# Performance work log

Measured on AMD Instinct MI355X. Metric: run time of the kernel, lower is better.

Reference implementation:

```python
"""Hybrid decoder trunk: DEPTH layers of [pre-RMSNorm -> parallel head groups (RetNet retention | NSA sparse attention | chunked gMLP spatial gating) -> one output projection -> residual] then [pre-RMSNorm -> SwiGLU FFN -> residual].

Inputs: x (BATCH, SEQ, D_MODEL) float32 plus per-layer parameters stacked on a leading DEPTH axis and one T5 relative-bias table (N_BUCKETS, N_NSA) shared by all layers.
Output: (BATCH, SEQ, D_MODEL).
All mixers are causal: position t reads positions <= t only.
"""
import math
import jax, jax.numpy as jnp
from jax import lax
import numpy as np

D_MODEL = 1024
BATCH = 2
SEQ = 8192
DEPTH = 2

HEAD_DIM = 64
N_RET = 6
N_NSA = 6
N_KV = 2
HPG = N_NSA // N_KV
N_GM = 4
GM_DIM = 64
RET_W = N_RET * HEAD_DIM
NSA_W = N_NSA * HEAD_DIM
GM_W = N_GM * GM_DIM
MIX_W = RET_W + NSA_W + GM_W
RET_CHUNK = 128
CMP_LEN = 32
CMP_STRIDE = 16
SEL_BLOCK = 64
N_SEL = 16
WINDOW = 512
Q_BLOCK = 128
GM_CHUNK = 128
N_BUCKETS = 32
MAX_DISTANCE = 128
ROPE_THETA = 10000.0
D_FF = -(-8 * D_MODEL // (3 * 256)) * 256
SPLIT_SIZES = (RET_W, RET_W, RET_W, RET_W, NSA_W, 3 * 2 * N_KV * HEAD_DIM, 3 * N_NSA, 2 * GM_W)
IN_W = sum(SPLIT_SIZES)
EPS = 1e-6
BIG = 1e9
NEG = -1e30


def rms_norm(x, gain=None):
    xf = x.astype(jnp.float32)
    y = xf * lax.rsqrt(jnp.mean(xf * xf, axis=-1, keepdims=True) + EPS)
    if gain is not None:
        y = y * gain.astype(jnp.float32)
    return y.astype(x.dtype)


def rope(x, pos):
    half = x.shape[-1] // 2
    inv = ROPE_THETA ** (-jnp.arange(half, dtype=jnp.float32) / half)
    ang = pos.astype(jnp.float32)[:, None] * inv[None, :]
    cos = jnp.cos(ang)[None, :, None, :]
    sin = jnp.sin(ang)[None, :, None, :]
    x1 = x[..., :half].astype(jnp.float32)
    x2 = x[..., half:].astype(jnp.float32)
    return jnp.concatenate([x1 * cos - x2 * sin, x2 * cos + x1 * sin], axis=-1).astype(x.dtype)


def t5_bucket(dist):
    n = jnp.maximum(dist, 0)
    max_exact = N_BUCKETS // 2
    nf = jnp.maximum(n, 1).astype(jnp.float32)
    large = max_exact + (jnp.log(nf / max_exact) / math.log(MAX_DISTANCE / max_exact)
                         * (N_BUCKETS - max_exact)).astype(jnp.int32)
    large = jnp.minimum(large, N_BUCKETS - 1)
    return jnp.where(n < max_exact, n, large)


def masked_softmax(logits, mask):
    s = jnp.where(mask, logits.astype(jnp.float32), NEG)
    return jax.nn.softmax(s, axis=-1) * mask


def retention(q, k, v, g):
    """RetNet multi-scale retention, chunkwise-recurrent form. q,k,v,g: (B,T,H,d) -> (B,T,H*d)."""
    B, T, H, d = q.shape
    C = RET_CHUNK
    nc = T // C
    f32 = jnp.float32
    to_chunks = lambda a: a.astype(f32).reshape(B, nc, C, H, d).transpose(0, 3, 1, 2, 4)
    qc, kc, vc = to_chunks(q), to_chunks(k * d ** -0.5), to_chunks(v)
    log_gamma = jnp.log(1.0 - 2.0 ** (-5.0 - jnp.arange(H, dtype=f32)))
    idx = jnp.arange(C, dtype=f32)
    diff = idx[:, None] - idx[None, :]
    decay = jnp.where(diff >= 0, jnp.exp(jnp.maximum(diff, 0.0)[None] * log_gamma[:, None, None]), 0.0)
    scores = jnp.einsum('bhcnd,bhcmd->bhcnm', qc, kc) * decay[:, None]
    inner = jnp.einsum('bhcnm,bhcme->bhcne', scores, vc)
    zeta = jnp.exp((C - 1 - idx)[None, :] * log_gamma[:, None])
    xi = jnp.exp((idx + 1)[None, :] * log_gamma[:, None])
    chunk_decay = jnp.exp(C * log_gamma)

    def step(R, kv):
        kt, vt = kv
        R_new = chunk_decay[None, :, None, None] * R + jnp.einsum('bhmd,bhme->bhde', kt * zeta[None, :, :, None], vt)
        return R_new, R

    R0 = jnp.zeros((B, H, d, d), f32)
    _, R_prev = lax.scan(step, R0, (kc.transpose(2, 0, 1, 3, 4), vc.transpose(2, 0, 1, 3, 4)))
    cross = jnp.einsum('bhcnd,cbhde->bhcne', qc, R_prev) * xi[None, :, None, :, None]
    o = (inner + cross).transpose(0, 2, 3, 1, 4).reshape(B, T, H, d)
    o = rms_norm(o) * jax.nn.silu(g.astype(f32))
    return o.reshape(B, T, H * d).astype(q.dtype)


def nsa(q, kv, gates, q_gain, k_gain, cmp_pe, cmp_w1, cmp_w2, rel_bias):
    """Native sparse attention. q (B,T,N_NSA,d); kv (B,T,3,2,N_KV,d) [branch, k/v]; gates (B,T,N_NSA,3)."""
    B, T, _, d = q.shape
    out_dtype = q.dtype
    q = rms_norm(q, q_gain) * d ** -0.5
    q = q.reshape(B, T, N_KV, HPG, d).transpose(0, 2, 3, 1, 4)
    kv = kv.transpose(2, 3, 0, 4, 1, 5)

    n_cmp = (T - CMP_LEN) // CMP_STRIDE + 1
    blk_idx = np.arange(n_cmp)[:, None] * CMP_STRIDE + np.arange(CMP_LEN)[None, :]

    def compress(a, j):
        blocks = a[:, :, blk_idx] + cmp_pe[j]
        flat = blocks.reshape(B, N_KV, n_cmp, CMP_LEN * d)
        return jax.nn.gelu(flat @ cmp_w1[j]) @ cmp_w2[j]

    k_cmp = rms_norm(compress(kv[0, 0], 0), k_gain[0])
    v_cmp = compress(kv[0, 1], 1)
    cmp_end = jnp.asarray(blk_idx[:, -1], jnp.int32)

    n_slc = T // SEL_BLOCK
    n_sel = min(N_SEL, n_slc)
    k_sel = rms_norm(kv[1, 0], k_gain[1]).reshape(B, N_KV, n_slc, SEL_BLOCK, d)
    v_sel = kv[1, 1].reshape(B, N_KV, n_slc, SEL_BLOCK, d)
    cs = np.arange(n_cmp)[:, None] * CMP_STRIDE
    ss = np.arange(n_slc)[None, :] * SEL_BLOCK
    overlap = np.clip(np.minimum(cs + CMP_LEN, ss + SEL_BLOCK) - np.maximum(cs, ss), 0, None) // CMP_STRIDE
    overlap = jnp.asarray(overlap, jnp.float32)

    pad = ((0, 0), (0, 0), (WINDOW, 0), (0, 0))
    k_win = jnp.pad(rms_norm(kv[2, 0], k_gain[2]), pad)
    v_win = jnp.pad(kv[2, 1], pad)

    gates_t = jax.nn.sigmoid(gates.astype(jnp.float32)).reshape(B, T, N_KV, HPG, 3).transpose(0, 2, 3, 1, 4)
    bias_tab = rel_bias.reshape(N_BUCKETS, N_KV, HPG)
    bi = jnp.arange(B)[:, None, None, None]
    gi = jnp.arange(N_KV)[None, :, None, None]
    K_SEL = n_sel * SEL_BLOCK

    def block(i):
        q0 = i * Q_BLOCK
        qb = lax.dynamic_slice_in_dim(q, q0, Q_BLOCK, axis=3)
        t = q0 + jnp.arange(Q_BLOCK, dtype=jnp.int32)

        dist_c = t[:, None] - cmp_end[None, :]
        bias_c = bias_tab[t5_bucket(dist_c)].transpose(2, 3, 0, 1)
        s_c = jnp.einsum('bghqd,bgnd->bghqn', qb, k_cmp) + bias_c
        p_c = masked_softmax(s_c, dist_c >= 0)
        o_c = jnp.einsum('bghqn,bgnd->bghqd', p_c, v_cmp)

        imp = jnp.einsum('bghqn,nj->bgqj', p_c, overlap)
        cur = (t // SEL_BLOCK)[:, None]
        j = jnp.arange(n_slc)[None, :]
        imp = jnp.where((j == 0) | (j == cur) | (j == cur - 1), BIG, imp)
        imp = jnp.where(j > cur, -BIG, imp)
        _, sel = lax.top_k(imp, n_sel)
        ks = k_sel[bi, gi, sel].reshape(B, N_KV, Q_BLOCK, K_SEL, d)
        vs = v_sel[bi, gi, sel].reshape(B, N_KV, Q_BLOCK, K_SEL, d)
        pos = sel[..., None] * SEL_BLOCK + jnp.arange(SEL_BLOCK, dtype=jnp.int32)
        dist_s = (t[None, None, :, None, None] - pos).reshape(B, N_KV, Q_BLOCK, K_SEL)
        bias_s = bias_tab[t5_bucket(dist_s), gi].transpose(0, 1, 4, 2, 3)
        s_s = jnp.einsum('bghqd,bgqkd->bghqk', qb, ks) + bias_s
        p_s = masked_softmax(s_s, (dist_s >= 0)[:, :, None])
        o_s = jnp.einsum('bghqk,bgqkd->bghqd', p_s, vs)

        kw = lax.dynamic_slice_in_dim(k_win, q0, WINDOW + Q_BLOCK, axis=2)
        vw = lax.dynamic_slice_in_dim(v_win, q0, WINDOW + Q_BLOCK, axis=2)
        s_pos = q0 - WINDOW + jnp.arange(WINDOW + Q_BLOCK, dtype=jnp.int32)
        dist_w = t[:, None] - s_pos[None, :]
        mask_w = (dist_w >= 0) & (dist_w < WINDOW) & (s_pos[None, :] >= 0)
        bias_w = bias_tab[t5_bucket(dist_w)].transpose(2, 3, 0, 1)
        s_w = jnp.einsum('bghqd,bgkd->bghqk', qb, kw) + bias_w
        p_w = masked_softmax(s_w, mask_w)
        o_w = jnp.einsum('bghqk,bgkd->bghqd', p_w, vw)

        g = lax.dynamic_slice_in_dim(gates_t, q0, Q_BLOCK, axis=3)
        return g[..., 0:1] * o_c + g[..., 1:2] * o_s + g[..., 2:3] * o_w

    out = lax.map(block, jnp.arange(T // Q_BLOCK, dtype=jnp.int32))
    return out.transpose(1, 0, 4, 2, 3, 5).reshape(B, T, N_NSA * d).astype(out_dtype)


def spatial_gating(z, ws, b):
    """Chunked causal gMLP spatial gating. z (B,T,2*GM_W) -> (B,T,GM_W)."""
    B, T, _ = z.shape
    nch = T // GM_CHUNK
    z = jax.nn.gelu(z)
    u, v = jnp.split(z, 2, axis=-1)
    v = rms_norm(v.reshape(B, nch, GM_CHUNK, N_GM, GM_DIM))
    causal = jnp.tril(jnp.ones((GM_CHUNK, GM_CHUNK), ws.dtype))
    sv = jnp.einsum('gts,bcsgd->bctgd', ws * causal, v) + b.T[None, None, :, :, None]
    return (u.reshape(B, nch, GM_CHUNK, N_GM, GM_DIM) * sv).reshape(B, T, GM_W)


def setup_inputs(seed: int = 0) -> dict:
    key = jax.random.key(seed)
    ks = jax.random.split(key, 16)
    f32 = jnp.float32
    nrm = lambda k, shape, scale: jax.random.normal(k, shape, f32) * scale
    return {
        "x": nrm(ks[0], (BATCH, SEQ, D_MODEL), 1.0),
        "attn_norm": 1.0 + nrm(ks[1], (DEPTH, D_MODEL), 0.02),
        "w_in": nrm(ks[2], (DEPTH, D_MODEL, IN_W), D_MODEL ** -0.5),
        "w_out": nrm(ks[3], (DEPTH, MIX_W, D_MODEL), MIX_W ** -0.5),
        "nsa_q_gain": 1.0 + nrm(ks[4], (DEPTH, HEAD_DIM), 0.02),
        "nsa_k_gain": 1.0 + nrm(ks[5], (DEPTH, 3, HEAD_DIM), 0.02),
        "cmp_pe": nrm(ks[6], (DEPTH, 2, CMP_LEN, HEAD_DIM), 0.1),
        "cmp_w1": nrm(ks[7], (DEPTH, 2, CMP_LEN * HEAD_DIM, HEAD_DIM), (CMP_LEN * HEAD_DIM) ** -0.5),
        "cmp_w2": nrm(ks[8], (DEPTH, 2, HEAD_DIM, HEAD_DIM), HEAD_DIM ** -0.5),
        "gm_ws": nrm(ks[9], (DEPTH, N_GM, GM_CHUNK, GM_CHUNK), GM_CHUNK ** -0.5),
        "gm_b": 1.0 + nrm(ks[10], (DEPTH, N_GM, GM_CHUNK), 0.02),
        "ffn_norm": 1.0 + nrm(ks[11], (DEPTH, D_MODEL), 0.02),
        "w_gate_up": nrm(ks[12], (DEPTH, D_MODEL, 2 * D_FF), D_MODEL ** -0.5),
        "w_down": nrm(ks[13], (DEPTH, D_FF, D_MODEL), D_FF ** -0.5),
        "rel_bias": nrm(ks[14], (N_BUCKETS, N_NSA), 0.5),
    }


def reference(x, attn_norm, w_in, w_out, nsa_q_gain, nsa_k_gain, cmp_pe, cmp_w1, cmp_w2,
              gm_ws, gm_b, ffn_norm, w_gate_up, w_down, rel_bias):
    B, T, _ = x.shape
    pos = jnp.arange(T, dtype=jnp.int32)
    split_points = [int(s) for s in np.cumsum(SPLIT_SIZES)[:-1]]
    for l in range(DEPTH):
        h = rms_norm(x, attn_norm[l])
        proj = h @ w_in[l]
        r_q, r_k, r_v, r_g, n_q, n_kv, n_g, gm_z = jnp.split(proj, split_points, axis=-1)
        hs = (B, T, N_RET, HEAD_DIM)
        ret_o = retention(rope(r_q.reshape(hs), pos), rope(r_k.reshape(hs), pos),
                          r_v.reshape(hs), r_g.reshape(hs))
        nsa_o = nsa(n_q.reshape(B, T, N_NSA, HEAD_DIM),
                    n_kv.reshape(B, T, 3, 2, N_KV, HEAD_DIM),
                    n_g.reshape(B, T, N_NSA, 3),
                    nsa_q_gain[l], nsa_k_gain[l], cmp_pe[l], cmp_w1[l], cmp_w2[l], rel_bias)
        gm_o = spatial_gating(gm_z, gm_ws[l], gm_b[l])
        mix = jnp.concatenate([ret_o, nsa_o.astype(ret_o.dtype), gm_o.astype(ret_o.dtype)], axis=-1)
        x = x + (mix @ w_out[l]).astype(x.dtype)
        h = rms_norm(x, ffn_norm[l])
        gate, up = jnp.split(h @ w_gate_up[l], 2, axis=-1)
        x = x + ((jax.nn.silu(gate) * up) @ w_down[l]).astype(x.dtype)
    return x
```

## Files before the change

kernel.hip:

```cpp
#include <hip/hip_runtime.h>
#include <hip/hip_cooperative_groups.h>
#include <stdint.h>
#include <stdio.h>
namespace cg = cooperative_groups;
namespace pg8 {
#define PG8_LAS __attribute__((address_space(3)))
typedef unsigned short bf16_t;
typedef short bf16x8 __attribute__((ext_vector_type(8)));
typedef float f32x4 __attribute__((ext_vector_type(4)));
typedef unsigned u32x4 __attribute__((ext_vector_type(4)));
constexpr int BM = 256, BK = 64, HALF = 128, HTB = HALF * BK * 2  , STAGE_BYTES = 8 * HTB, NXCD = 8, WGM = 8;

__host__ __device__ __forceinline__ int lds_byte(int r, int c) { const int st = (r >> 4) * 2 + (c >> 5), rr = r & 15, cc = c & 31, ob = rr * 64 + cc * 2; return st * 1024 + (ob ^ (((ob >> 9) & 1) << 5)); }
__host__ __device__ __forceinline__ void stage_rc(int b, int& R, int& C) { const int st = b / 1024, sb = b % 1024, swz = sb ^ (((sb >> 9) & 1) << 5); R = (st >> 1) * 16 + swz / 64; C = (st & 1) * 32 + (swz % 64) / 2; }
__host__ __device__ __forceinline__ int perm32(int rho) { const int n = rho >> 4, i = rho & 15; return 8 * (i >> 2) + 4 * n + (i & 3); }

struct Unit { int pm, pn; };
struct Gemm { const bf16_t* A; const bf16_t* Bt; int M, N, K; };

struct StaticOrder {
    int nM, nN, nwg, G, c;
    __host__ __device__ void init(int M, int N, int G_, int c_) { nM = M / BM; nN = N / BM; nwg = nM * nN; G = G_; c = c_; }
    __host__ __device__ bool next(int i, Unit& u) const {
        const long L = (long)i * G + c; if (L >= nwg) return false;
        int wgid = (int)L; { const int q = nwg / NXCD, r = nwg % NXCD, xcd = wgid % NXCD, off = wgid / NXCD; wgid = (xcd < r ? xcd * (q + 1) : r * (q + 1) + (xcd - r) * q) + off; }
        const int nig = WGM * nN, gid = wgid / nig, fm = gid * WGM, gsz = (nM - fm) < WGM ? (nM - fm) : WGM;
        u.pm = fm + ((wgid % nig) % gsz); u.pn = (wgid % nig) / gsz; return true;
    }
    __device__ __forceinline__ void a_ready(const Unit&) const {}
    __device__ __forceinline__ void done(const Unit&) const {}
};

struct OneUnit {
    int pm, pn; bool have;
    __host__ __device__ bool next(int i, Unit& u) const { if (i > 0 || !have) return false; u.pm = pm; u.pn = pn; return true; }
    __device__ __forceinline__ void a_ready(const Unit&) const {}
    __device__ __forceinline__ void done(const Unit&) const {}
};
__device__ __forceinline__ unsigned cvt_pk_bf16(float lo, float hi) { unsigned r; asm volatile("v_cvt_pk_bf16_f32 %0, %1, %2" : "=v"(r) : "v"(lo), "v"(hi)); return r; }
typedef float f32x2 __attribute__((ext_vector_type(2)));
template <class Epi, class Sched, bool ALIGN_EPI = false, bool SP2 = false>
__device__ __forceinline__ void gemm_phase(PG8_LAS unsigned char* lds, const Gemm g, const Sched& S, const Epi& E, const int tid) {
    const int wid = __builtin_amdgcn_readfirstlane(tid >> 6), lane = tid & 63, wr = wid >> 2, wc = wid & 3, fr = lane & 15, fq = lane >> 4;
    const int K = g.K, nt = K / BK;
    unsigned voffA[2], voffB[2];
#pragma unroll
    for (int i = 0; i < 2; ++i) { int R, C; stage_rc(tid * 16 + i * 8192, R, C); const int Rb = Epi::PERM ? ((R & ~31) + perm32(R & 31)) : R;
        voffA[i] = (unsigned)(R * K + C) * 2u; voffB[i] = (unsigned)(Rb * K + C) * 2u; }
    const size_t kstep = (size_t)(BK * 2);
    const size_t hstep = (size_t)HALF * K * 2;
    const size_t tstep = 2 * hstep;
    const unsigned ldsw = (unsigned)wid * 1024u;
    const int aoff = lds_byte(wr * 64 + fr, fq * 8), boff = lds_byte(wc * 32 + fr, fq * 8);
#define PG8_SA(b, h) (((b) * 2 + (h)) * HTB)
#define PG8_SB(b, h) ((4 + (b) * 2 + (h)) * HTB)
#define PG8_STAGE(bufoff, gbase, voff) do { _Pragma("unroll") for (int _i = 0; _i < 2; ++_i) \
        __builtin_amdgcn_global_load_lds((const unsigned*)((const char*)(gbase) + (voff)[_i]), (PG8_LAS unsigned*)(lds + (bufoff) + ldsw + _i * 8192), 16, 0, 0); } while (0)
#define PG8_LDA(dst, b, h) do { _Pragma("unroll") for (int m = 0; m < 4; ++m) _Pragma("unroll") for (int k = 0; k < 2; ++k) dst[m][k] = *(const PG8_LAS bf16x8*)(lds + PG8_SA(b, h) + aoff + m * 2048 + k * 1024); } while (0)
#define PG8_LDB(dst, b, h) do { _Pragma("unroll") for (int n = 0; n < 2; ++n) _Pragma("unroll") for (int k = 0; k < 2; ++k) dst[n][k] = *(const PG8_LAS bf16x8*)(lds + PG8_SB(b, h) + boff + n * 2048 + k * 1024); } while (0)
#define PG8_MMA(ai, bj, At, Bt) do { __builtin_amdgcn_s_setprio(1); _Pragma("unroll") for (int m = 0; m < 4; ++m) _Pragma("unroll") for (int n = 0; n < 2; ++n) _Pragma("unroll") for (int k = 0; k < 2; ++k) \
        acc[ai][bj][m][n] = __builtin_amdgcn_mfma_f32_16x16x32_bf16(Bt[n][k], At[m][k], acc[ai][bj][m][n], 0, 0, 0); __builtin_amdgcn_s_setprio(0); } while (0)
#define PG8_WAIT_V(n) asm volatile("s_waitcnt vmcnt(" #n ")" ::: "memory")
#define PG8_WAIT_L(n) asm volatile("s_waitcnt lgkmcnt(" #n ")" ::: "memory")
#define PG8_BAR __builtin_amdgcn_s_barrier()
#define PG8_SCHED __builtin_amdgcn_sched_barrier(0)
    Unit cur, nxt; int ui = 0;
    if (!S.next(0, cur)) return;
    f32x4 acc[2][2][4][2];
#pragma unroll
    for (int a = 0; a < 2; ++a)
#pragma unroll
        for (int b = 0; b < 2; ++b)
#pragma unroll
            for (int m = 0; m < 4; ++m)
#pragma unroll
                for (int n = 0; n < 2; ++n) acc[a][b][m][n] = (f32x4){0.f, 0.f, 0.f, 0.f};
    bf16x8 At[4][2], B0[2][2], B1[2][2];
    const char* cA = (const char*)g.A + (size_t)cur.pm * tstep; const char* cB = (const char*)g.Bt + (size_t)cur.pn * tstep;
    S.a_ready(cur);
    if constexpr (SP2) {
        PG8_STAGE(PG8_SB(0, 0), cB, voffB); PG8_STAGE(PG8_SB(0, 1), cB + hstep, voffB); PG8_STAGE(PG8_SA(0, 0), cA, voffA); PG8_STAGE(PG8_SA(0, 1), cA + hstep, voffA);
        if (wr == 1) PG8_BAR;
        PG8_WAIT_V(2); PG8_BAR;
        PG8_STAGE(PG8_SB(1, 0), cB + kstep, voffB); PG8_STAGE(PG8_SA(1, 0), cA + kstep, voffA); PG8_STAGE(PG8_SB(1, 1), cB + hstep + kstep, voffB);
        PG8_WAIT_V(6); PG8_BAR;
    } else {
        PG8_STAGE(PG8_SB(0, 0), cB, voffB); PG8_STAGE(PG8_SA(0, 0), cA, voffA); PG8_STAGE(PG8_SB(0, 1), cB + hstep, voffB); PG8_STAGE(PG8_SA(0, 1), cA + hstep, voffA);
        if (wr == 1) PG8_BAR;
        PG8_WAIT_V(4); PG8_BAR;
        PG8_STAGE(PG8_SB(1, 0), cB + kstep, voffB); PG8_STAGE(PG8_SA(1, 0), cA + kstep, voffA); PG8_STAGE(PG8_SB(1, 1), cB + hstep + kstep, voffB);
        PG8_WAIT_V(6); PG8_BAR;
    }
    for (;;) {
        const bool has_next = S.next(ui + 1, nxt);
        const char* nA = has_next ? (const char*)g.A + (size_t)nxt.pm * tstep : cA; const char* nB = has_next ? (const char*)g.Bt + (size_t)nxt.pn * tstep : cB;
        for (int t = 0; t < nt; t += 2) {
            const bool last = (t == nt - 2);
            const char* a1 = cA + (size_t)(t + 1) * kstep;
            const char* a2 = last ? nA : cA + (size_t)(t + 2) * kstep; const char* b2 = last ? nB : cB + (size_t)(t + 2) * kstep;
            const char* a3 = a2 + kstep; const char* b3 = b2 + kstep;
            if (last && has_next) S.a_ready(nxt);
            if constexpr (SP2) {
            PG8_LDB(B0, 0, 0); PG8_LDB(B1, 0, 1); PG8_SCHED; PG8_LDA(At, 0, 0); PG8_STAGE(PG8_SA(1, 1), a1 + hstep, voffA);
            PG8_WAIT_V(8); PG8_WAIT_L(0); PG8_BAR; PG8_MMA(0, 0, At, B0); PG8_MMA(0, 1, At, B1); PG8_BAR; PG8_SCHED;
            PG8_LDA(At, 0, 1); PG8_STAGE(PG8_SB(0, 0), b2, voffB); PG8_STAGE(PG8_SB(0, 1), b2 + hstep, voffB); PG8_STAGE(PG8_SA(0, 0), a2, voffA);
            PG8_WAIT_V(8); PG8_WAIT_L(0); PG8_BAR; PG8_MMA(1, 0, At, B0); PG8_MMA(1, 1, At, B1); PG8_BAR; PG8_SCHED;
            PG8_LDB(B0, 1, 0); PG8_LDB(B1, 1, 1); PG8_SCHED; PG8_LDA(At, 1, 0); PG8_STAGE(PG8_SA(0, 1), a2 + hstep, voffA);
            PG8_WAIT_V(8); PG8_WAIT_L(0); PG8_BAR; PG8_MMA(0, 0, At, B0); PG8_MMA(0, 1, At, B1); PG8_BAR; PG8_SCHED;
            PG8_LDA(At, 1, 1); PG8_STAGE(PG8_SB(1, 0), b3, voffB); PG8_STAGE(PG8_SB(1, 1), b3 + hstep, voffB); PG8_STAGE(PG8_SA(1, 0), a3, voffA);
            PG8_WAIT_V(8); PG8_WAIT_L(0); PG8_BAR; PG8_MMA(1, 0, At, B0); PG8_MMA(1, 1, At, B1); PG8_BAR; PG8_SCHED;
            } else {
            PG8_LDB(B0, 0, 0); PG8_SCHED; PG8_LDA(At, 0, 0); PG8_STAGE(PG8_SA(1, 1), a1 + hstep, voffA);
            PG8_WAIT_L(8); PG8_BAR; PG8_WAIT_L(0); PG8_MMA(0, 0, At, B0); PG8_BAR; PG8_SCHED;
            PG8_LDB(B1, 0, 1); PG8_STAGE(PG8_SB(0, 0), b2, voffB);
            PG8_BAR; PG8_WAIT_L(0); PG8_MMA(0, 1, At, B1); PG8_BAR;
            PG8_LDA(At, 0, 1); PG8_STAGE(PG8_SA(0, 0), a2, voffA);
            PG8_BAR; PG8_WAIT_L(0); PG8_MMA(1, 0, At, B0); PG8_BAR; PG8_SCHED;
            PG8_STAGE(PG8_SB(0, 1), b2 + hstep, voffB);
            PG8_WAIT_V(6); PG8_BAR; PG8_MMA(1, 1, At, B1); PG8_BAR;
            PG8_LDB(B0, 1, 0); PG8_SCHED; PG8_LDA(At, 1, 0); PG8_STAGE(PG8_SA(0, 1), a2 + hstep, voffA);
            PG8_WAIT_L(8); PG8_BAR; PG8_WAIT_L(0); PG8_MMA(0, 0, At, B0); PG8_BAR; PG8_SCHED;
            PG8_LDB(B1, 1, 1); PG8_STAGE(PG8_SB(1, 0), b3, voffB);
            PG8_BAR; PG8_WAIT_L(0); PG8_MMA(0, 1, At, B1); PG8_BAR;
            PG8_LDA(At, 1, 1); PG8_STAGE(PG8_SA(1, 0), a3, voffA);
            PG8_BAR; PG8_WAIT_L(0); PG8_MMA(1, 0, At, B0); PG8_BAR; PG8_SCHED;
            PG8_STAGE(PG8_SB(1, 1), b3 + hstep, voffB);
            PG8_WAIT_V(6); PG8_BAR; PG8_MMA(1, 1, At, B1); PG8_BAR;
            }
        }
        if constexpr (ALIGN_EPI) { if (wr == 0) PG8_BAR; }
        if constexpr (!Epi::AFTER_DRAIN) { E(acc, cur, wr, wc, fr, fq); S.done(cur); }
        if (!has_next) break;
#pragma unroll
        for (int a = 0; a < 2; ++a)
#pragma unroll
            for (int b = 0; b < 2; ++b)
#pragma unroll
                for (int m = 0; m < 4; ++m)
#pragma unroll
                    for (int n = 0; n < 2; ++n) acc[a][b][m][n] = (f32x4){0.f, 0.f, 0.f, 0.f};
        cur = nxt; cA = nA; cB = nB; ++ui;
        if constexpr (ALIGN_EPI) { if (wr == 1) PG8_BAR; }
    }
    PG8_WAIT_V(0);
    if constexpr (!ALIGN_EPI) { if (wr == 0) PG8_BAR; }
    PG8_BAR;
    if constexpr (Epi::AFTER_DRAIN) { E.fused(acc, cur, wr, wc, fr, fq, lds, wid, lane); S.done(cur); }
#undef PG8_SA
#undef PG8_SB
#undef PG8_STAGE
#undef PG8_LDA
#undef PG8_LDB
#undef PG8_MMA
#undef PG8_WAIT_V
#undef PG8_WAIT_L
#undef PG8_BAR
#undef PG8_SCHED
}
}

#ifndef PG8_SP2
#define PG8_SP2 true
#endif
#ifndef PG8_ALIGN
#define PG8_ALIGN true
#endif

typedef unsigned short bf16_t;
typedef float f32x4 __attribute__((ext_vector_type(4)));
typedef unsigned u32x4 __attribute__((ext_vector_type(4)));
#define LAS __attribute__((address_space(3)))

#define T_ 8192
#define M_ 16384
#define D_ 1024
#define INW 3218
#define NPROJ 3328
#define DFF 2816
#define EPS 1e-6f
#define NTHR 512

struct Cx { int tid, bid, G, wv; };
__device__ __forceinline__ int lane_id() { int l; asm volatile("v_mbcnt_lo_u32_b32 %0, -1, 0\n\tv_mbcnt_hi_u32_b32 %0, -1, %0" : "=v"(l)); return l; }
struct P {
  const float *x, *attn_norm, *w_in, *w_out, *q_gain, *k_gain, *cmp_pe, *cmp_w1, *cmp_w2, *gm_ws, *gm_b, *ffn_norm, *w_gu, *w_down, *rel_bias;
  float* out; unsigned char* ws;
};

constexpr size_t MiB = 1u << 20;
constexpr size_t OFF_HB = 0;
constexpr size_t OFF_ACT = 0;
constexpr size_t OFF_MIX = 100 * MiB;
constexpr size_t OFF_GATES = 132 * MiB;
constexpr size_t OFF_KC = 134 * MiB;
constexpr size_t OFF_VC = 134 * MiB + 512 * 1024;
constexpr size_t OFF_RS = 135 * MiB;
constexpr size_t OFF_ROPE = 148 * MiB;
constexpr size_t OFF_WIN = 152 * MiB;
constexpr size_t OFF_WO = 165 * MiB;
constexpr size_t OFF_WGU = 169 * MiB;
constexpr size_t OFF_WD = 191 * MiB;
constexpr size_t OFF_XB = 204 * MiB;
constexpr size_t OFF_SSQ = 236 * MiB;
constexpr size_t OFF_SELQ = 237 * MiB;
constexpr size_t OFF_CTR = 238 * MiB;
constexpr size_t OFF_BAR = 238 * MiB + 65536;
constexpr size_t OFF_RT = 239 * MiB;
constexpr size_t OFF_W1T = 245 * MiB;
constexpr size_t OFF_C1 = 246 * MiB;
constexpr size_t OFF_WSB = 246 * MiB + 65536;
constexpr size_t OFF_BTAB = 247 * MiB;

constexpr int LDS_BYTES = 147456;

__device__ __forceinline__ float bf2f(bf16_t v) { return __uint_as_float(((unsigned)v) << 16); }
__device__ __forceinline__ bf16_t f2bf(float f) { unsigned u = __float_as_uint(f); u += 0x7fffu + ((u >> 16) & 1u); return (bf16_t)(u >> 16); }
__device__ __forceinline__ unsigned pk2(float lo, float hi) { unsigned r; asm("v_cvt_pk_bf16_f32 %0, %1, %2" : "=v"(r) : "v"(lo), "v"(hi)); return r; }
__device__ __forceinline__ float gelu_tanh(float x) { const float y = -2.3022082f * (x + 0.044715f * x * x * x); return x * __builtin_amdgcn_rcpf(1.f + __builtin_amdgcn_exp2f(y)); }
__device__ __forceinline__ float sigmoidf(float x) { return __builtin_amdgcn_rcpf(1.f + __builtin_amdgcn_exp2f(-1.4426950408889634f * x)); }
#define rsqrtf(x) __builtin_amdgcn_rsqf(x)
__device__ __forceinline__ float wave_sum(float v) {
#pragma unroll
  for (int o = 1; o < 64; o <<= 1) v += __shfl_xor(v, o);
  return v;
}
__device__ __forceinline__ float wave_max(float v) {
#pragma unroll
  for (int o = 1; o < 64; o <<= 1) v = fmaxf(v, __shfl_xor(v, o));
  return v;
}
__device__ __forceinline__ int t5_bucket(int n) {
  if (n < 16) return n;
  int b = 16;
  b += (n >= 19); b += (n >= 21); b += (n >= 24); b += (n >= 27); b += (n >= 31); b += (n >= 35); b += (n >= 40); b += (n >= 46);
  b += (n >= 52); b += (n >= 59); b += (n >= 67); b += (n >= 77); b += (n >= 87); b += (n >= 99); b += (n >= 113);
  return b;
}
#define WSYNC() do { __builtin_amdgcn_fence(__ATOMIC_RELEASE, "wavefront"); __builtin_amdgcn_wave_barrier(); __builtin_amdgcn_fence(__ATOMIC_ACQUIRE, "wavefront"); } while (0)

__device__ __forceinline__ int proj_col0(int g) { return (g < 42) ? 64 * g : 2706 + 64 * (g - 42); }
__device__ __forceinline__ float row_rstd(const float* ssq, int row, int fq) {
  const f32x4 s = *(const f32x4*)(ssq + (size_t)row * 16 + 4 * fq);
  float t = (s[0] + s[1]) + (s[2] + s[3]);
  t += __shfl_xor(t, 16); t += __shfl_xor(t, 32);
  return rsqrtf(t * (1.f / D_) + EPS);
}
struct EpiProj {
  static constexpr bool PERM = true, AFTER_DRAIN = false;
  const float* ssq; bf16_t* HB; float* gates; const float2* rope; const float* q_gain; const float* k_gain;
  __device__ __forceinline__ void operator()(const f32x4 (&acc)[2][2][4][2], const pg8::Unit& u, int wr, int wc, int fr, int fq) const {
    const int gidx = u.pn * 4 + wc;
    if (gidx > 50) return;
    int type; float sc = 1.f; const float* gn = nullptr;
    float dec_l2 = 0.f;
    if (gidx < 12) { type = 0; sc = (gidx >= 6) ? 0.125f : 1.f; const float lg2 = log2f(1.f - exp2f(-5.f - (float)(gidx % 6))); dec_l2 = (gidx >= 6) ? -lg2 : lg2; }
    else if (gidx < 24) type = 1;
    else if (gidx < 30) { type = 2; gn = q_gain; sc = 0.125f * 1.4426950408889634f; }
    else if (gidx == 34 || gidx == 35) { type = 2; gn = k_gain + 64; }
    else if (gidx == 38 || gidx == 39) { type = 2; gn = k_gain + 128; }
    else if (gidx < 42) type = 1;
    else if (gidx < 46) type = 3;
    else if (gidx < 50) type = 4;
    else type = 5;
    float gv[2][8];
#pragma unroll
    for (int bj = 0; bj < 2; ++bj)
#pragma unroll
      for (int i = 0; i < 8; ++i) gv[bj][i] = (type == 2) ? gn[32 * bj + 8 * fq + i] * sc : 1.f;
#pragma unroll
    for (int ai = 0; ai < 2; ++ai)
#pragma unroll
      for (int m = 0; m < 4; ++m) {
        const int row = u.pm * 256 + ai * 128 + wr * 64 + m * 16 + fr;
        const float rstd = row_rstd(ssq, row, fq);
        float v[2][8];
#pragma unroll
        for (int bj = 0; bj < 2; ++bj)
#pragma unroll
          for (int n = 0; n < 2; ++n)
#pragma unroll
            for (int e = 0; e < 4; ++e) v[bj][4 * n + e] = acc[ai][bj][m][n][e] * rstd;
        if (type == 0) {
          const float2* tb = rope + (size_t)(row & (T_ - 1)) * 32 + 8 * fq;
          const float scr = sc * exp2f((float)(row & 127) * dec_l2);
#pragma unroll
          for (int i = 0; i < 8; ++i) { const float2 cs = tb[i]; const float x1 = v[0][i], x2 = v[1][i]; v[0][i] = (x1 * cs.x - x2 * cs.y) * scr; v[1][i] = (x2 * cs.x + x1 * cs.y) * scr; }
        }
        if (type == 3 || type == 4) {
#pragma unroll
          for (int bj = 0; bj < 2; ++bj)
#pragma unroll
            for (int i = 0; i < 8; ++i) v[bj][i] = gelu_tanh(v[bj][i]);
        }
        if (type == 2 || type == 4) {
          float ss = 0.f;
#pragma unroll
          for (int bj = 0; bj < 2; ++bj)
#pragma unroll
            for (int i = 0; i < 8; ++i) ss += v[bj][i] * v[bj][i];
          ss += __shfl_xor(ss, 16); ss += __shfl_xor(ss, 32);
          const float rs = rsqrtf(ss * (1.f / 64.f) + EPS);
#pragma unroll
          for (int bj = 0; bj < 2; ++bj)
#pragma unroll
            for (int i = 0; i < 8; ++i) v[bj][i] = v[bj][i] * rs * gv[bj][i];
        }
        if (type == 5) {
          float* gp = gates + (size_t)row * 24 + 8 * fq;
#pragma unroll
          for (int i = 0; i < 8; ++i) if (8 * fq + i < 18) gp[i] = sigmoidf(v[0][i]);
        } else {
          bf16_t* dst = HB + ((size_t)gidx * M_ + row) * 64 + 8 * fq;
#pragma unroll
          for (int bj = 0; bj < 2; ++bj) { u32x4 w; w.x = pk2(v[bj][0], v[bj][1]); w.y = pk2(v[bj][2], v[bj][3]); w.z = pk2(v[bj][4], v[bj][5]); w.w = pk2(v[bj][6], v[bj][7]); *(u32x4*)(dst + 32 * bj) = w; }
        }
      }
  }
};
struct EpiRes {
  static constexpr bool PERM = true, AFTER_DRAIN = false;
  const float* xin32; float* xout32; bf16_t* xb; float* ssq;
  __device__ __forceinline__ void operator()(const f32x4 (&acc)[2][2][4][2], const pg8::Unit& u, int wr, int wc, int fr, int fq) const {
#pragma unroll
    for (int ai = 0; ai < 2; ++ai)
#pragma unroll
      for (int m = 0; m < 4; ++m) {
        const int row = u.pm * 256 + ai * 128 + wr * 64 + m * 16 + fr;
        float ss = 0.f;
#pragma unroll
        for (int bj = 0; bj < 2; ++bj) {
          const size_t o = (size_t)row * D_ + u.pn * 256 + bj * 128 + wc * 32 + 8 * fq;
          f32x4 x0, x1;
          if (xin32) { x0 = *(const f32x4*)(xin32 + o); x1 = *(const f32x4*)(xin32 + o + 4); }
          else { const u32x4 w = *(const u32x4*)(xb + o); x0 = (f32x4){__uint_as_float(w.x << 16), __uint_as_float(w.x & 0xffff0000u), __uint_as_float(w.y << 16), __uint_as_float(w.y & 0xffff0000u)};
                 x1 = (f32x4){__uint_as_float(w.z << 16), __uint_as_float(w.z & 0xffff0000u), __uint_as_float(w.w << 16), __uint_as_float(w.w & 0xffff0000u)}; }
          const f32x4 y0 = x0 + acc[ai][bj][m][0], y1 = x1 + acc[ai][bj][m][1];
          if (xout32) { *(f32x4*)(xout32 + o) = y0; *(f32x4*)(xout32 + o + 4) = y1; }
          else { u32x4 w; w.x = pk2(y0[0], y0[1]); w.y = pk2(y0[2], y0[3]); w.z = pk2(y1[0], y1[1]); w.w = pk2(y1[2], y1[3]); *(u32x4*)(xb + o) = w;
            ss += (y0[0] * y0[0] + y0[1] * y0[1]) + (y0[2] * y0[2] + y0[3] * y0[3]) + (y1[0] * y1[0] + y1[1] * y1[1]) + (y1[2] * y1[2] + y1[3] * y1[3]); }
        }
        if (!xout32) { ss += __shfl_xor(ss, 16); ss += __shfl_xor(ss, 32);
          if (fq == 0) ssq[(size_t)row * 16 + u.pn * 4 + wc] = ss; }
      }
  }
};
struct EpiGU {
  static constexpr bool PERM = true, AFTER_DRAIN = false;
  const float* ssq; bf16_t* act;
  __device__ __forceinline__ void operator()(const f32x4 (&acc)[2][2][4][2], const pg8::Unit& u, int wr, int wc, int fr, int fq) const {
#pragma unroll
    for (int ai = 0; ai < 2; ++ai)
#pragma unroll
      for (int m = 0; m < 4; ++m) {
        const int row = u.pm * 256 + ai * 128 + wr * 64 + m * 16 + fr;
        const float rstd = row_rstd(ssq, row, fq);
        float a[8];
#pragma unroll
        for (int n = 0; n < 2; ++n)
#pragma unroll
          for (int e = 0; e < 4; ++e) { const float g = acc[ai][0][m][n][e] * rstd, up = acc[ai][1][m][n][e] * rstd; a[4 * n + e] = g * sigmoidf(g) * up; }
        u32x4 w; w.x = pk2(a[0], a[1]); w.y = pk2(a[2], a[3]); w.z = pk2(a[4], a[5]); w.w = pk2(a[6], a[7]);
        *(u32x4*)(act + (size_t)row * DFF + u.pn * 128 + wc * 32 + 8 * fq) = w;
      }
  }
};

__device__ __forceinline__ void transpose_item(const float* W, int K, int ldw, const float* gain, bf16_t* WT, int v0, int src0, int nvalid, int k0, LAS float* scr, int lane) {
  const int col = lane & 31;
  float wv[32];
#pragma unroll
  for (int i = 0; i < 32; ++i) { const int kk = 2 * i + (lane >> 5); wv[i] = (col < nvalid) ? W[(size_t)(k0 + kk) * ldw + src0 + col] : 0.f; }
#pragma unroll
  for (int i = 0; i < 32; ++i) { const int kk = 2 * i + (lane >> 5); scr[kk * 33 + col] = gain ? wv[i] * gain[k0 + kk] : wv[i]; }
  asm volatile("s_waitcnt lgkmcnt(0)" ::: "memory");
  const int c = lane & 7;
#pragma unroll
  for (int j = 0; j < 4; ++j) { const int n = (lane >> 3) + 8 * j; const LAS float* s = scr + (8 * c) * 33 + n;
    u32x4 o; o.x = pk2(s[0 * 33], s[1 * 33]); o.y = pk2(s[2 * 33], s[3 * 33]); o.z = pk2(s[4 * 33], s[5 * 33]); o.w = pk2(s[6 * 33], s[7 * 33]);
    *(u32x4*)(WT + (size_t)(v0 + n) * K + k0 + 8 * c) = o; }
  asm volatile("s_waitcnt lgkmcnt(0)" ::: "memory");
}
__device__ __forceinline__ void convert_weights(const P& p, LAS unsigned char* lds, int wave, int lane, int gw, int NGW, int it0, int it1) {
  LAS float* scr = (LAS float*)(lds + wave * 16384);
  for (int it = it0 + gw; it < it1; it += NGW) {
    const int layer = it / 6400; int r = it % 6400;
    if (r < 1664) {
      const int vb = r >> 4, kb = r & 15, v0 = vb * 32, pn = v0 >> 8, bj = (v0 >> 7) & 1, wc = (v0 >> 5) & 3, g = pn * 4 + wc;
      int src0 = 0, nvalid = 32;
      if (g < 50) src0 = proj_col0(g) + 32 * bj; else if (g == 50 && bj == 0) { src0 = 2688; nvalid = 18; } else nvalid = 0;
      transpose_item(p.w_in + (size_t)layer * D_ * INW, D_, INW, p.attn_norm + layer * D_, (bf16_t*)(p.ws + OFF_WIN) + (size_t)layer * NPROJ * D_, v0, src0, nvalid, kb * 64, scr, lane);
      continue;
    }
    r -= 1664;
    if (r < 512) { const int vb = r >> 4, kb = r & 15;
      transpose_item(p.w_out + (size_t)layer * D_ * D_, D_, D_, nullptr, (bf16_t*)(p.ws + OFF_WO) + (size_t)layer * D_ * D_, vb * 32, vb * 32, 32, kb * 64, scr, lane); continue; }
    r -= 512;
    if (r < 2816) { const int vb = r >> 4, kb = r & 15, v0 = vb * 32, pn = v0 >> 8, bj = (v0 >> 7) & 1, c0 = v0 & 127;
      transpose_item(p.w_gu + (size_t)layer * D_ * 2 * DFF, D_, 2 * DFF, p.ffn_norm + layer * D_, (bf16_t*)(p.ws + OFF_WGU) + (size_t)layer * 2 * DFF * D_, v0, bj * DFF + 128 * pn + c0, 32, kb * 64, scr, lane); continue; }
    r -= 2816;
    { const int vb = r / 44, kb = r % 44;
      transpose_item(p.w_down + (size_t)layer * DFF * D_, DFF, D_, nullptr, (bf16_t*)(p.ws + OFF_WD) + (size_t)layer * D_ * DFF, vb * 32, vb * 32, 32, kb * 64, scr, lane); }
  }
}
__device__ __forceinline__ void ph_prologue(const Cx& cx, const P& p, LAS unsigned char* lds) {
  const int tid = cx.tid, lane = tid & 63, wave = tid >> 6;
  LAS float* scr = (LAS float*)(lds + wave * 16384);
  const int gw = cx.bid * 8 + wave, NGW = cx.G * 8;
  convert_weights(p, lds, wave, lane, gw, NGW, 0, 1664);
  bf16_t* XB = (bf16_t*)(p.ws + OFF_XB); float* ssq = (float*)(p.ws + OFF_SSQ);
  for (int r = gw; r < M_; r += 2 * NGW) {
    const int r2 = r + NGW;
    const f32x4* xa = (const f32x4*)(p.x + (size_t)r * D_); const f32x4* xb2 = (const f32x4*)(p.x + (size_t)((r2 < M_) ? r2 : r) * D_);
    f32x4 va[4], vb[4];
#pragma unroll
    for (int j = 0; j < 4; ++j) { va[j] = xa[lane + 64 * j]; vb[j] = xb2[lane + 64 * j]; }
    float sa = 0.f, sb = 0.f;
#pragma unroll
    for (int j = 0; j < 4; ++j) { sa += (va[j][0] * va[j][0] + va[j][1] * va[j][1]) + (va[j][2] * va[j][2] + va[j][3] * va[j][3]); sb += (vb[j][0] * vb[j][0] + vb[j][1] * vb[j][1]) + (vb[j][2] * vb[j][2] + vb[j][3] * vb[j][3]);
      *(uint2*)(XB + (size_t)r * D_ + (lane + 64 * j) * 4) = make_uint2(pk2(va[j][0], va[j][1]), pk2(va[j][2], va[j][3]));
      if (r2 < M_) *(uint2*)(XB + (size_t)r2 * D_ + (lane + 64 * j) * 4) = make_uint2(pk2(vb[j][0], vb[j][1]), pk2(vb[j][2], vb[j][3])); }
    sa = wave_sum(sa); sb = wave_sum(sb);
    if (lane < 16) { ssq[(size_t)r * 16 + lane] = (lane == 0) ? sa : 0.f; if (r2 < M_) ssq[(size_t)r2 * 16 + lane] = (lane == 0) ? sb : 0.f; }
  }
  if (cx.bid == 0 && tid < 128) ((unsigned*)(p.ws + OFF_CTR))[tid] = 0u;
  for (int it = gw; it < 256; it += NGW) { const int mj = it >> 6, vb = (it >> 5) & 1, kb = it & 31;
    transpose_item(p.cmp_w1 + (size_t)mj * 2048 * 64, 2048, 64, nullptr, (bf16_t*)(p.ws + OFF_W1T) + (size_t)mj * 64 * 2048, vb * 32, vb * 32, 32, kb * 64, scr, lane); }
  for (int it = gw; it < 256; it += NGW) { const int mj = it >> 6, f = it & 63; const float* w1 = p.cmp_w1 + (size_t)mj * 2048 * 64 + f; const float* pe = p.cmp_pe + (size_t)mj * 2048;
    float a = 0.f; for (int i = lane; i < 2048; i += 64) a += pe[i] * w1[(size_t)i * 64];
    a = wave_sum(a); if (lane == 0) ((float*)(p.ws + OFF_C1))[it] = a; }
  for (int i = cx.bid * NTHR + tid; i < 6 * 768; i += cx.G * NTHR) { const int hd = i / 768, k = i % 768; float v = 0.f;
    if (k < 115) v = (k == 0) ? -1e30f : p.rel_bias[t5_bucket(k - 1) * 6 + hd] * 1.4426950408889634f;
    else if (k >= 128 && k < 642) { const int kk = k - 128; v = (kk == 0 || kk == 513) ? -1e30f : p.rel_bias[t5_bucket(kk - 1) * 6 + hd] * 1.4426950408889634f; }
    ((float*)(p.ws + OFF_BTAB))[i] = v; }
  for (int i = cx.bid * NTHR + tid; i < 2 * 4 * 128 * 128; i += cx.G * NTHR) { const int tt = (i >> 7) & 127, ss = i & 127; ((bf16_t*)(p.ws + OFF_WSB))[i] = (ss <= tt) ? f2bf(p.gm_ws[i]) : (bf16_t)0; }
  float2* tab = (float2*)(p.ws + OFF_ROPE);
  for (int i = cx.bid * NTHR + tid; i < T_ * 32; i += cx.G * NTHR) {
    const int t = i >> 5, k = i & 31;
    const float inv = powf(10000.0f, -(float)k / 32.0f);
    const float ang = (float)t * inv;
    tab[i] = make_float2(cosf(ang), sinf(ang));
  }
}
namespace att {
using bf16x8 = __attribute__((ext_vector_type(8))) short;
using s16x4 = __attribute__((ext_vector_type(4))) short;
using f32x16 = __attribute__((ext_vector_type(16))) float;
constexpr int NW = 8, QBLK = 32, QB = 256, KVBLK = 64;
constexpr int SLOTB = 8192, LDS_K = 0, LDS_V = 3 * SLOTB, LDS_WS = 6 * SLOTB, LDS_OST = LDS_WS + NW * 256, LDS_TAB = LDS_OST + NW * 8192, LDS_SELW = LDS_TAB + 2304, LDS_END = LDS_SELW + NW * 512;
static_assert(LDS_END <= 131072, "attention LDS");
constexpr float NEGBIG = -1e30f;
#define SBAR() __builtin_amdgcn_sched_barrier(0)
#define PIN(x) asm volatile("" : "+v"(x))
#define MFMA(a, b, c) __builtin_amdgcn_mfma_f32_32x32x16_bf16(a, b, c, 0, 0, 0)
#define WAIT_BAR(N) asm volatile("s_waitcnt vmcnt(" #N ") lgkmcnt(0)\n\ts_barrier" ::: "memory")
__device__ __forceinline__ int crow(int r, int hi) { return (r & 3) + 8 * (r >> 2) + 4 * hi; }
__device__ __forceinline__ unsigned cvtpk(float lo, float hi) { unsigned r; asm("v_cvt_pk_bf16_f32 %0, %1, %2" : "=v"(r) : "v"(lo), "v"(hi)); return r; }
__device__ __forceinline__ void glds16(const void* g, unsigned lds_base) {
  unsigned sv; asm volatile("s_mov_b32 %0, m0\n\ts_mov_b32 m0, %2\n\ts_nop 0\n\tglobal_load_lds_dwordx4 %1, off\n\ts_mov_b32 m0, %0" : "=&s"(sv) : "v"(g), "s"(lds_base) : "memory"); }
typedef __attribute__((address_space(3))) const char* lds_cptr;
typedef short v4i16_t __attribute__((ext_vector_type(4)));
__device__ __forceinline__ void kload2(bf16x8* kf, lds_cptr kp, int d0) { kf[2 * d0] = *(const __attribute__((address_space(3))) bf16x8*)(kp + d0 * 2048); kf[2 * d0 + 1] = *(const __attribute__((address_space(3))) bf16x8*)(kp + d0 * 2048 + 512); }
__device__ __forceinline__ s16x4 vtr(lds_cptr p) { return __builtin_bit_cast(s16x4, __builtin_amdgcn_ds_read_tr16_b64_v4i16((__attribute__((address_space(3))) v4i16_t*)p)); }
#define MX3(a, b, c) __builtin_fmaxf(__builtin_fmaxf((a), (b)), (c))
__device__ __forceinline__ float rowmax(const f32x16& p0, const f32x16& p1) {
  float a = MX3(p0[0], p0[1], p1[0]), b = MX3(p0[2], p0[3], p1[1]); a = MX3(a, p1[2], p1[3]);
#pragma unroll
  for (int r = 4; r < 16; r += 4) { a = MX3(a, p0[r], p0[r + 1]); b = MX3(b, p0[r + 2], p0[r + 3]); a = MX3(a, p1[r], p1[r + 1]); b = MX3(b, p1[r + 2], p1[r + 3]); }
  float m = __builtin_fmaxf(a, b); auto rr = __builtin_amdgcn_permlane32_swap(__float_as_uint(m), __float_as_uint(m), false, false);
  return __builtin_fmaxf(__uint_as_float(rr[0]), __uint_as_float(rr[1])); }
template <int S, int IMAX>
__device__ __forceinline__ void bias_hook(f32x16& p0, f32x16& p1, int dl, const __attribute__((address_space(3))) float* tab) {
#pragma unroll
  for (int r = 0; r < 16; ++r) { const int c = (r & 3) + 8 * (r >> 2); const int d0 = dl - S * c, d1 = d0 - 32 * S;
    p0[r] += tab[1 + min(max(d0, -1), IMAX)]; p1[r] += tab[1 + min(max(d1, -1), IMAX)]; } }

template <int MODE>
__device__ __forceinline__ void nsa_pass(const int tid, const bf16_t* Qrows, const bf16_t* __restrict__ Kt0, const bf16_t* __restrict__ Vt0, const int NT, const int dq, const float b31,
                                         const float* gate, char* lds, const bool first) {
  constexpr int S = (MODE == 2) ? 16 : 1, IMAX = (MODE == 1) ? 512 : 113; constexpr float REF = 8.f;
  const int lane = tid & 63, r32 = lane & 31, hi = lane >> 5; const int wid = __builtin_amdgcn_readfirstlane(tid >> 6);
  const bf16_t* Qw = Qrows + (size_t)(wid * QBLK) * 64;
  const unsigned lds0 = (unsigned)(uintptr_t)lds; float* wsf = (float*)(lds + LDS_WS) + wid * 64;
  const __attribute__((address_space(3))) float* tab = (const __attribute__((address_space(3))) float*)(uintptr_t)(lds0 + LDS_TAB);
  const __attribute__((address_space(3))) unsigned* selw = (const __attribute__((address_space(3))) unsigned*)(uintptr_t)(lds0 + LDS_SELW + wid * 512);
  const bf16_t* ksrc = Kt0 + (size_t)lane * 64 + wid * 8;
  const bf16_t* vsrc = Vt0 + (size_t)(16 * (wid & 3) + (lane >> 2)) * 64 + (wid >> 2) * 32 + (lane & 3) * 8;
  const unsigned kdst = lds0 + LDS_K + wid * 1024, vdst = lds0 + LDS_V + wid * 1024;
#define DMA_K(t, slot) glds16(ksrc + (size_t)(t) * KVBLK * 64, (unsigned)__builtin_amdgcn_readfirstlane(kdst + (slot)))
#define DMA_V(t, slot) glds16(vsrc + (size_t)(t) * KVBLK * 64, (unsigned)__builtin_amdgcn_readfirstlane(vdst + (slot)))
  const lds_cptr vp0 = (lds_cptr)(uintptr_t)lds0 + LDS_V + ((lane >> 4) & 1) * 32 + (lane & 3) * 8 + (4 * hi + ((lane & 15) >> 2)) * 64;
  const lds_cptr kp0 = (lds_cptr)(uintptr_t)lds0 + LDS_K + hi * 1024 + r32 * 16;
  DMA_K(0, 0); DMA_V(0, 0); DMA_K(1, SLOTB);
  bf16x8 qr[4];
#pragma unroll
  for (int d0 = 0; d0 < 4; ++d0) qr[d0] = *reinterpret_cast<const bf16x8*>(&Qw[(size_t)r32 * 64 + d0 * 16 + hi * 8]);
  float l_reg = 0.f; f32x16 o[2]; o[0] = f32x16{}; o[1] = f32x16{};
  f32x16 zero16 = f32x16{}; PIN(zero16);
  const int qrel = wid * QBLK + r32;
  const int dlq = dq + qrel - S * 4 * hi;
  f32x16 pA0, pA1, pB0, pB1; bf16x8 kf[8]; s16x4 vlo[8], vhi[8]; u32x4 pw0, pw1, pw2, pw3;
  int sl_prev = 0, sl_cur = 0, sl_next = SLOTB;
#define ROT() do { sl_prev = sl_cur; sl_cur = sl_next; sl_next = (sl_next == 2 * SLOTB) ? 0 : sl_next + SLOTB; } while (0)
#define EX(v) __builtin_amdgcn_exp2f((v) + nmh)
#define SELBIT(t) ((MODE == 0) ? (((selw[(t)] >> r32) & 1u) != 0u) : true)
  DMA_K(2, 2 * SLOTB);
  WAIT_BAR(3);
  _Pragma("unroll") for (int d0 = 0; d0 < 4; ++d0) kload2(kf, kp0, d0);
  pA0 = MFMA(kf[0], qr[0], zero16); pA1 = MFMA(kf[1], qr[0], zero16); pA0 = MFMA(kf[2], qr[1], pA0); pA1 = MFMA(kf[3], qr[1], pA1);
  pA0 = MFMA(kf[4], qr[2], pA0); pA1 = MFMA(kf[5], qr[2], pA1); pA0 = MFMA(kf[6], qr[3], pA0); pA1 = MFMA(kf[7], qr[3], pA1);
  { const bool band0 = (MODE != 0) || (NT < 8);
    if (band0) bias_hook<S, IMAX>(pA0, pA1, dlq, tab);
    const float bc = band0 ? 0.f : b31; const bool sb = SELBIT(0);
    const float nmh = sb ? bc - REF : NEGBIG;
#pragma unroll
    for (int r = 0; r < 16; ++r) { pA0[r] = EX(pA0[r]); pA1[r] = EX(pA1[r]); } }
  WAIT_BAR(0);
  DMA_K(3, 0); DMA_V(1, SLOTB); ROT();
  _Pragma("unroll") for (int d0 = 0; d0 < 4; ++d0) kload2(kf, kp0 + sl_cur, d0);
  WAIT_BAR(2);
#define PKW(P, i) cvtpk(P[i], P[i + 1])
#define PAF(k) __builtin_bit_cast(bf16x8, pw##k)
#define VFR(i) (bf16x8){vlo[i][0], vlo[i][1], vlo[i][2], vlo[i][3], vhi[i][0], vhi[i][1], vhi[i][2], vhi[i][3]}
#define VRD(i) do { vlo[i] = vtr(vp_ + (((i) >> 2) * 4096 + ((i) & 3) * 1024)); vhi[i] = vtr(vp_ + (((i) >> 2) * 4096 + ((i) & 3) * 1024 + 512)); } while (0)
#define KRD(G, d0) do { if (G) { kload2(kf, kp0 + sl_next, d0); SBAR(); } } while (0)
#define GAPA(MF, a0, a1, a2, a3, W0, W1, PW) do { MF; sacc += a0; sacc += a1; sacc += a2; sacc += a3; W0; W1; PIN(PW); PIN(sacc); SBAR(); } while (0)
#define GAPB(MF, X, i) do { MF; X[i] = EX(X[i]); X[i + 1] = EX(X[i + 1]); X[i + 2] = EX(X[i + 2]); X[i + 3] = EX(X[i + 3]); PIN(X); SBAR(); } while (0)
#define STEP(C0, C1, P0, P1, t, MASK, GK, GV, GL) do { SBAR(); \
    const lds_cptr vp_ = vp0 + sl_prev; \
    VRD(0); SBAR(); float sacc = P0[0] + P0[1]; \
                    GAPA(C0 = MFMA(kf[0], qr[0], zero16), P0[2], P0[3], P0[4], P0[5],     pw0[0] = PKW(P0, 0),  pw0[1] = PKW(P0, 2),  pw0); \
    VRD(4); SBAR(); GAPA(C1 = MFMA(kf[1], qr[0], zero16), P0[6], P0[7], P0[8], P0[9],     pw0[2] = PKW(P0, 4),  pw0[3] = PKW(P0, 6),  pw0); \
    VRD(1); SBAR(); GAPA(C0 = MFMA(kf[2], qr[1], C0),    P0[10], P0[11], P0[12], P0[13], pw1[0] = PKW(P0, 8),  pw1[1] = PKW(P0, 10), pw1); \
    VRD(5); SBAR(); GAPA(C1 = MFMA(kf[3], qr[1], C1),    P0[14], P0[15], P1[0], P1[1],   pw1[2] = PKW(P0, 12), pw1[3] = PKW(P0, 14), pw1); \
    VRD(2); SBAR(); GAPA(C0 = MFMA(kf[4], qr[2], C0),    P1[2], P1[3], P1[4], P1[5],     pw2[0] = PKW(P1, 0),  pw2[1] = PKW(P1, 2),  pw2); \
    VRD(6); SBAR(); GAPA(C1 = MFMA(kf[5], qr[2], C1),    P1[6], P1[7], P1[8], P1[9],     pw2[2] = PKW(P1, 4),  pw2[3] = PKW(P1, 6),  pw2); \
    VRD(3); SBAR(); GAPA(C0 = MFMA(kf[6], qr[3], C0),    P1[10], P1[11], P1[12], P1[13], pw3[0] = PKW(P1, 8),  pw3[1] = PKW(P1, 10), pw3); \
    VRD(7); SBAR(); GAPA(C1 = MFMA(kf[7], qr[3], C1),    P1[14], P1[15], 0.f, 0.f,       pw3[2] = PKW(P1, 12), pw3[3] = PKW(P1, 14), pw3); \
    l_reg += sacc; \
    if (GK) DMA_K((t) + 3, sl_cur); if (GV) DMA_V((t) + 1, sl_next); \
    if (MASK) bias_hook<S, IMAX>(C0, C1, dlq - S * 64 * (t), tab); \
    const float bc_ = (MASK) ? 0.f : b31; const bool sb_ = SELBIT(t); \
    const float nmh = sb_ ? bc_ - REF : NEGBIG; SBAR(); \
    GAPB(o[0] = MFMA(PAF(0), VFR(0), o[0]), C0, 0);              GAPB(o[1] = MFMA(PAF(0), VFR(4), o[1]), C0, 4); \
    KRD(GL, 0); GAPB(o[0] = MFMA(PAF(1), VFR(1), o[0]), C0, 8);  KRD(GL, 1); GAPB(o[1] = MFMA(PAF(1), VFR(5), o[1]), C0, 12); \
    KRD(GL, 2); GAPB(o[0] = MFMA(PAF(2), VFR(2), o[0]), C1, 0);  KRD(GL, 3); GAPB(o[1] = MFMA(PAF(2), VFR(6), o[1]), C1, 4); \
    GAPB(o[0] = MFMA(PAF(3), VFR(3), o[0]), C1, 8);              GAPB(o[1] = MFMA(PAF(3), VFR(7), o[1]), C1, 12); \
    } while (0)
  int t = 1;
  if (MODE == 0) {
    for (; t + 7 < NT; t += 2) {
      STEP(pB0, pB1, pA0, pA1, t, false, true, true, true);     WAIT_BAR(2); ROT();
      STEP(pA0, pA1, pB0, pB1, t + 1, false, true, true, true); WAIT_BAR(2); ROT();
    }
  }
#define ENDW(tt) do { if ((tt) + 3 < NT) { WAIT_BAR(2); } else if ((tt) + 2 < NT) { WAIT_BAR(1); } else { WAIT_BAR(0); } } while (0)
  for (; t + 1 < NT; t += 2) {
    STEP(pB0, pB1, pA0, pA1, t, true, (t + 3 < NT), (t + 1 < NT), (t + 1 < NT));         ENDW(t);     ROT();
    STEP(pA0, pA1, pB0, pB1, t + 1, true, (t + 4 < NT), (t + 2 < NT), (t + 2 < NT));     ENDW(t + 1); ROT();
  }
  STEP(pB0, pB1, pA0, pA1, NT - 1, true, false, false, false);
  { float sacc = pB0[0] + pB0[1];
#pragma unroll
    for (int r = 2; r < 16; ++r) sacc += pB0[r];
#pragma unroll
    for (int r = 0; r < 16; ++r) sacc += pB1[r];
    l_reg += sacc;
    pw0 = (u32x4){PKW(pB0, 0), PKW(pB0, 2), PKW(pB0, 4), PKW(pB0, 6)}; pw1 = (u32x4){PKW(pB0, 8), PKW(pB0, 10), PKW(pB0, 12), PKW(pB0, 14)};
    pw2 = (u32x4){PKW(pB1, 0), PKW(pB1, 2), PKW(pB1, 4), PKW(pB1, 6)}; pw3 = (u32x4){PKW(pB1, 8), PKW(pB1, 10), PKW(pB1, 12), PKW(pB1, 14)};
    const lds_cptr vp_ = vp0 + sl_cur; _Pragma("unroll") for (int i = 0; i < 8; ++i) VRD(i);
    o[0] = MFMA(PAF(0), VFR(0), o[0]); o[1] = MFMA(PAF(0), VFR(4), o[1]); o[0] = MFMA(PAF(1), VFR(1), o[0]); o[1] = MFMA(PAF(1), VFR(5), o[1]);
    o[0] = MFMA(PAF(2), VFR(2), o[0]); o[1] = MFMA(PAF(2), VFR(6), o[1]); o[0] = MFMA(PAF(3), VFR(3), o[0]); o[1] = MFMA(PAF(3), VFR(7), o[1]); }
  { auto rr = __builtin_amdgcn_permlane32_swap(__float_as_uint(l_reg), __float_as_uint(l_reg), false, false); l_reg = __uint_as_float(rr[0]) + __uint_as_float(rr[1]); }
  if (hi == 0) wsf[32 + r32] = (l_reg > 0.f) ? gate[(size_t)qrel * 24] / l_reg : 0.f;
  asm volatile("s_waitcnt lgkmcnt(0)" ::: "memory");
  float rli[16];
#pragma unroll
  for (int r = 0; r < 16; ++r) rli[r] = wsf[32 + crow(r, hi)];
  float* stg = (float*)(lds + LDS_OST) + wid * 2048;
  if (first) {
#pragma unroll
    for (int r = 0; r < 16; ++r) { const int orow = crow(r, hi);
#pragma unroll
      for (int d0 = 0; d0 < 2; ++d0) stg[orow * 64 + d0 * 32 + r32] = o[d0][r] * rli[r]; }
  } else {
#pragma unroll
    for (int r = 0; r < 16; ++r) { const int orow = crow(r, hi);
#pragma unroll
      for (int d0 = 0; d0 < 2; ++d0) stg[orow * 64 + d0 * 32 + r32] += o[d0][r] * rli[r]; }
  }
  asm volatile("s_waitcnt lgkmcnt(0)\n\ts_barrier" ::: "memory");
#undef DMA_K
#undef DMA_V
#undef ROT
#undef EX
#undef SELBIT
#undef PKW
#undef PAF
#undef VFR
#undef VRD
#undef KRD
#undef ENDW
#undef GAPA
#undef GAPB
#undef STEP
}
#undef SBAR
#undef PIN
#undef MFMA
#undef WAIT_BAR
#undef MX3
}

#define L2E 1.4426950408889634f
__device__ __forceinline__ void topk_unit(const Cx& cx, const P& p, int u, char* lds) {
  using att::bf16x8; using att::f32x16;
  const int tid = cx.tid, lane = tid & 63, r32 = lane & 31, hi = lane >> 5, wid = cx.wv, grp = wid & 3, half = wid >> 2;
  const int qb = 63 - (u >> 2), bg = u & 3, b = bg >> 1, g = bg & 1, q0 = qb * 128;
  const int ntile64 = ((((q0 + 127) >> 4) + 1) + 63) >> 6;
  const bf16_t* KCb = (const bf16_t*)(p.ws + OFF_KC) + (size_t)bg * 512 * 64;
  const unsigned lds0 = (unsigned)(uintptr_t)lds;
  constexpr int L_IMP = 65536, L_LSUM = 131072 + 1024, L_TAB = 139264;
  for (int i = tid; i < ntile64 * 512; i += NTHR) { const int n = i >> 3, c = i & 7;
    *(u32x4*)(lds + (n >> 6) * 8192 + c * 1024 + (n & 63) * 16) = *(const u32x4*)(KCb + (size_t)n * 64 + c * 8); }
  float* tabw = (float*)(lds + L_TAB);
  for (int i = tid; i < 3 * 115; i += NTHR) { const int h = i / 115, k = i % 115; tabw[i] = ((const float*)(p.ws + OFF_BTAB))[(g * 3 + h) * 768 + k]; }
  float* impw = (float*)(lds + L_IMP) + wid * 2048;
#pragma unroll
  for (int s2 = 0; s2 < 32; ++s2) impw[s2 * 64 + lane] = 0.f;
  __syncthreads();
  const __attribute__((address_space(3))) float* tab = (const __attribute__((address_space(3))) float*)(uintptr_t)(lds0 + L_TAB);
  const att::lds_cptr kp0 = (att::lds_cptr)(uintptr_t)lds0 + hi * 1024 + r32 * 16;
  const int tq0 = q0 + grp * 32, t = tq0 + r32, cur = tq0 >> 6;
  const int NT32 = ((tq0 >> 4) + 1 + 31) >> 5;
  const int Th = (NT32 + 1) >> 1, T0 = half ? Th : 0, T1 = half ? NT32 : Th;
  const int nfar = (tq0 - 144) >> 4;
  const int Tnear0 = (nfar >= 31) ? ((nfar - 31) >> 5) + 1 : 0;
  const bf16_t* HB = (const bf16_t*)(p.ws + OFF_HB);
  float b31[3];
#pragma unroll
  for (int h = 0; h < 3; ++h) b31[h] = p.rel_bias[31 * 6 + g * 3 + h] * L2E;
  const int dl0 = t - 31 - 64 * hi;
  f32x16 zero16 = f32x16{}; asm volatile("" : "+v"(zero16));
#define TK_SCORES(T, h, sv) do { const att::lds_cptr kp_ = kp0 + ((T) >> 1) * 8192 + ((T) & 1) * 512; \
    const bf16x8 k0_ = *(const __attribute__((address_space(3))) bf16x8*)(kp_), k1_ = *(const __attribute__((address_space(3))) bf16x8*)(kp_ + 2048), \
                 k2_ = *(const __attribute__((address_space(3))) bf16x8*)(kp_ + 4096), k3_ = *(const __attribute__((address_space(3))) bf16x8*)(kp_ + 6144); \
    sv = __builtin_amdgcn_mfma_f32_32x32x16_bf16(k0_, qr[0], zero16, 0, 0, 0); sv = __builtin_amdgcn_mfma_f32_32x32x16_bf16(k1_, qr[1], sv, 0, 0, 0); \
    sv = __builtin_amdgcn_mfma_f32_32x32x16_bf16(k2_, qr[2], sv, 0, 0, 0); sv = __builtin_amdgcn_mfma_f32_32x32x16_bf16(k3_, qr[3], sv, 0, 0, 0); \
    if ((T) >= Tnear0) { const int dl_ = dl0 - 512 * (T); _Pragma("unroll") for (int r = 0; r < 16; ++r) { const int c_ = (r & 3) + 8 * (r >> 2); sv[r] = __builtin_amdgcn_exp2f(sv[r] + tab[(h) * 115 + 1 + min(max(dl_ - 16 * c_, -1), 113)]); } } \
    else { _Pragma("unroll") for (int r = 0; r < 16; ++r) sv[r] = __builtin_amdgcn_exp2f(sv[r] + b31[h]); } } while (0)
  float U[3][32]; float l[3];
#pragma unroll
  for (int h = 0; h < 3; ++h) {
    const bf16_t* Qh = HB + ((size_t)(24 + g * 3 + h) * M_ + (size_t)b * T_ + tq0) * 64;
    bf16x8 qr[4];
#pragma unroll
    for (int d0 = 0; d0 < 4; ++d0) qr[d0] = *reinterpret_cast<const bf16x8*>(Qh + (size_t)r32 * 64 + d0 * 16 + hi * 8);
    float lh = 0.f, carry = 0.f;
    if (half == 1 && T0 < T1) { f32x16 sv; TK_SCORES(T0 - 1, h, sv); carry = __shfl_xor(sv[15], 32); }
#define TK_FINISH(tt_, sv_) do { float body[4], pt[4], a_ = 0.f; \
        _Pragma("unroll") for (int g4 = 0; g4 < 4; ++g4) { const float s3 = (sv_[4 * g4] + sv_[4 * g4 + 1]) + sv_[4 * g4 + 2]; body[g4] = 2.f * s3 + sv_[4 * g4 + 3]; a_ += s3 + sv_[4 * g4 + 3]; } \
        lh += a_; \
        _Pragma("unroll") for (int k = 0; k < 4; ++k) pt[k] = __shfl_xor(sv_[4 * k + 3], 32); \
        U[h][(tt_) * 4 + 0] = body[0] + (hi ? pt[0] : carry); U[h][(tt_) * 4 + 1] = body[1] + (hi ? pt[1] : pt[0]); \
        U[h][(tt_) * 4 + 2] = body[2] + (hi ? pt[2] : pt[1]); U[h][(tt_) * 4 + 3] = body[3] + (hi ? pt[3] : pt[2]); \
        carry = pt[3]; } while (0)
#pragma unroll
    for (int tp = 0; tp < 4; ++tp) {
      const int T = T0 + 2 * tp;
      if (T + 1 < T1 && T + 1 < Tnear0) {
        const att::lds_cptr ka_ = kp0 + (T >> 1) * 8192 + (T & 1) * 512, kb_ = kp0 + ((T + 1) >> 1) * 8192 + ((T + 1) & 1) * 512;
        f32x16 sa, sb;
        { const bf16x8 a0 = *(const __attribute__((address_space(3))) bf16x8*)(ka_), a1 = *(const __attribute__((address_space(3))) bf16x8*)(ka_ + 2048), a2 = *(const __attribute__((address_space(3))) bf16x8*)(ka_ + 4096), a3 = *(const __attribute__((address_space(3))) bf16x8*)(ka_ + 6144);
          const bf16x8 b0 = *(const __attribute__((address_space(3))) bf16x8*)(kb_), b1 = *(const __attribute__((address_space(3))) bf16x8*)(kb_ + 2048), b2 = *(const __attribute__((address_space(3))) bf16x8*)(kb_ + 4096), b3 = *(const __attribute__((address_space(3))) bf16x8*)(kb_ + 6144);
          sa = __builtin_amdgcn_mfma_f32_32x32x16_bf16(a0, qr[0], zero16, 0, 0, 0); sb = __builtin_amdgcn_mfma_f32_32x32x16_bf16(b0, qr[0], zero16, 0, 0, 0);
          sa = __builtin_amdgcn_mfma_f32_32x32x16_bf16(a1, qr[1], sa, 0, 0, 0);     sb = __builtin_amdgcn_mfma_f32_32x32x16_bf16(b1, qr[1], sb, 0, 0, 0);
          sa = __builtin_amdgcn_mfma_f32_32x32x16_bf16(a2, qr[2], sa, 0, 0, 0);     sb = __builtin_amdgcn_mfma_f32_32x32x16_bf16(b2, qr[2], sb, 0, 0, 0);
          sa = __builtin_amdgcn_mfma_f32_32x32x16_bf16(a3, qr[3], sa, 0, 0, 0);     sb = __builtin_amdgcn_mfma_f32_32x32x16_bf16(b3, qr[3], sb, 0, 0, 0); }
#pragma unroll
        for (int r = 0; r < 16; ++r) { sa[r] = __builtin_amdgcn_exp2f(sa[r] + b31[h]); sb[r] = __builtin_amdgcn_exp2f(sb[r] + b31[h]); }
        TK_FINISH(2 * tp, sa); TK_FINISH(2 * tp + 1, sb);
      } else {
        if (T < T1) { f32x16 sv; TK_SCORES(T, h, sv); TK_FINISH(2 * tp, sv); }
        else { U[h][tp * 8 + 0] = 0.f; U[h][tp * 8 + 1] = 0.f; U[h][tp * 8 + 2] = 0.f; U[h][tp * 8 + 3] = 0.f; }
        if (T + 1 < T1) { f32x16 sv; TK_SCORES(T + 1, h, sv); TK_FINISH(2 * tp + 1, sv); }
        else { U[h][tp * 8 + 4] = 0.f; U[h][tp * 8 + 5] = 0.f; U[h][tp * 8 + 6] = 0.f; U[h][tp * 8 + 7] = 0.f; }
      }
    }
#undef TK_FINISH
    l[h] = lh;
  }
  { float* ls = (float*)(lds + L_LSUM);
#pragma unroll
    for (int h = 0; h < 3; ++h) ls[((grp * 2 + half) * 3 + h) * 64 + lane] = l[h]; }
  __syncthreads();
  { const float* ls = (const float*)(lds + L_LSUM); float rl[3];
#pragma unroll
    for (int h = 0; h < 3; ++h) { float lt = ls[((grp * 2 + 0) * 3 + h) * 64 + lane] + ls[((grp * 2 + 1) * 3 + h) * 64 + lane]; lt += __shfl_xor(lt, 32); rl[h] = (lt > 0.f) ? 1.f / lt : 0.f; }
#pragma unroll
    for (int i = 0; i < 32; ++i) impw[i * 64 + lane] = (U[0][i] * rl[0] + U[1][i] * rl[1]) + U[2][i] * rl[2]; }
#undef TK_SCORES
  __syncthreads();
  {
    const int qq = 16 * half + (lane & 15), part = lane >> 4, srcw = part >> 1, shi = part & 1;
    const float* ip = (const float*)(lds + L_IMP) + (grp + 4 * srcw) * 2048 + qq + 32 * shi;
    const int tbase = srcw ? Th : 0;
    unsigned v[32];
#pragma unroll
    for (int i = 0; i < 32; ++i) { const int j = 8 * (tbase + (i >> 2)) + 2 * (i & 3) + shi; v[i] = (j >= 1 && j <= cur - 2) ? __float_as_uint(ip[i * 64]) : 0u; }
    unsigned tau = 0u;
    if (cur >= 16) {
      unsigned thr = 0x7fffffffu;
#pragma unroll 1
      for (int rnd = 0; rnd < 13; ++rnd) {
        unsigned m0 = 0u, m1 = 0u, m2 = 0u, m3 = 0u;
#pragma unroll
        for (int i = 0; i < 32; i += 4) { m0 = max(m0, (v[i] < thr) ? v[i] : 0u); m1 = max(m1, (v[i + 1] < thr) ? v[i + 1] : 0u); m2 = max(m2, (v[i + 2] < thr) ? v[i + 2] : 0u); m3 = max(m3, (v[i + 3] < thr) ? v[i + 3] : 0u); }
        unsigned m = max(max(m0, m1), max(m2, m3));
        m = max(m, (unsigned)__shfl_xor((int)m, 16)); m = max(m, (unsigned)__shfl_xor((int)m, 32));
        thr = m;
      }
      tau = thr;
    }
    unsigned w0 = 0u, w1 = 0u, w2 = 0u, w3 = 0u;
#pragma unroll
    for (int i = 0; i < 32; ++i) { const int j = 8 * (tbase + (i >> 2)) + 2 * (i & 3) + shi;
      const bool ok = (j >= 1 && j <= cur - 2) && (v[i] >= tau); const unsigned m = ok ? (1u << (j & 31)) : 0u; const int wq = j >> 5;
      w0 |= (wq == 0) ? m : 0u; w1 |= (wq == 1) ? m : 0u; w2 |= (wq == 2) ? m : 0u; w3 |= (wq == 3) ? m : 0u; }
    w0 |= (unsigned)__shfl_xor((int)w0, 16); w1 |= (unsigned)__shfl_xor((int)w1, 16); w2 |= (unsigned)__shfl_xor((int)w2, 16); w3 |= (unsigned)__shfl_xor((int)w3, 16);
    w0 |= (unsigned)__shfl_xor((int)w0, 32); w1 |= (unsigned)__shfl_xor((int)w1, 32); w2 |= (unsigned)__shfl_xor((int)w2, 32); w3 |= (unsigned)__shfl_xor((int)w3, 32);
#pragma unroll
    for (int f = 0; f < 3; ++f) { const int jf = (f == 0) ? 0 : (f == 1) ? cur - 1 : cur; if (jf >= 0) { const unsigned m = 1u << (jf & 31); const int wq = jf >> 5;
        w0 |= (wq == 0) ? m : 0u; w1 |= (wq == 1) ? m : 0u; w2 |= (wq == 2) ? m : 0u; w3 |= (wq == 3) ? m : 0u; } }
    if (part == 0) *(uint4*)((unsigned*)(p.ws + OFF_SELQ) + ((size_t)bg * T_ + tq0 + qq) * 4) = make_uint4(w0, w1, w2, w3);
  }
  __syncthreads();
}
__device__ __forceinline__ void nsa_unit(const Cx& cx, const P& p, int u, char* lds) {
  const int tid = cx.tid, lane = tid & 63, r32 = lane & 31, wid = tid >> 6;
  const int qb = 31 - u / 12, bgh = u % 12, b = bgh / 6, g = (bgh / 3) & 1, h = bgh % 3, head = g * 3 + h;
  const size_t rowb = (size_t)b * T_; const int q0 = qb * 256;
  const bf16_t* HB = (const bf16_t*)(p.ws + OFF_HB);
  const bf16_t* Qrows = HB + ((size_t)(24 + head) * M_ + rowb + q0) * 64;
  const float* gate0 = (const float*)(p.ws + OFF_GATES) + (rowb + q0) * 24 + head * 3;
  float* tabw = (float*)(lds + att::LDS_TAB);
  const float b31 = p.rel_bias[31 * 6 + head] * L2E;
  { const uint4 mq = *(const uint4*)((const unsigned*)(p.ws + OFF_SELQ) + ((size_t)(b * 2 + g) * T_ + q0 + wid * 32 + r32) * 4);
    unsigned* sw = (unsigned*)(lds + att::LDS_SELW) + wid * 128;
    const int nblk = 4 * qb + 4;
#pragma unroll
    for (int w4 = 0; w4 < 4; ++w4) { const unsigned w = (w4 == 0) ? mq.x : (w4 == 1) ? mq.y : (w4 == 2) ? mq.z : mq.w;
      if (32 * w4 < nblk) { for (int j = 0; j < 32; ++j) { const unsigned long long bal = __ballot((w >> j) & 1u); if (lane == 0) sw[32 * w4 + j] = (unsigned)bal; } } } }
  const float* btab = (const float*)(p.ws + OFF_BTAB) + head * 768;
  if (tid < 115) tabw[tid] = btab[tid];
  att::nsa_pass<0>(tid, Qrows, HB + ((size_t)(34 + g) * M_ + rowb) * 64, HB + ((size_t)(36 + g) * M_ + rowb) * 64, 4 * qb + 4, q0, b31, gate0 + 1, lds, true);
  for (int i = tid; i < 514; i += NTHR) tabw[i] = btab[128 + i];
  { const int t0 = (qb >= 2) ? 4 * qb - 8 : 0;
    att::nsa_pass<1>(tid, Qrows, HB + ((size_t)(38 + g) * M_ + rowb + 64 * t0) * 64, HB + ((size_t)(40 + g) * M_ + rowb + 64 * t0) * 64, 4 * qb + 4 - t0, q0 - 64 * t0, b31, gate0 + 2, lds, false); }
  if (tid < 115) tabw[tid] = btab[tid];
  { const int nt = (qb < 16) ? 4 : (qb < 24) ? 6 : 8;
    att::nsa_pass<2>(tid, Qrows, (const bf16_t*)(p.ws + OFF_KC) + (size_t)(b * 2 + g) * 512 * 64, (const bf16_t*)(p.ws + OFF_VC) + (size_t)(b * 2 + g) * 512 * 64, nt, q0 - 31, b31, gate0, lds, false); }
  { const float* stg = (const float*)(lds + att::LDS_OST) + wid * 2048;
    bf16_t* mixw = (bf16_t*)(p.ws + OFF_MIX) + (rowb + q0 + wid * 32) * D_ + 384 + head * 64;
#pragma unroll
    for (int i = 0; i < 4; ++i) { const int row = i * 8 + (lane >> 3), ch = lane & 7;
      const f32x4 a0 = *(const f32x4*)(stg + row * 64 + ch * 8), a1 = *(const f32x4*)(stg + row * 64 + ch * 8 + 4);
      u32x4 w; w.x = pk2(a0[0], a0[1]); w.y = pk2(a0[2], a0[3]); w.z = pk2(a1[0], a1[1]); w.w = pk2(a1[2], a1[3]);
      *(u32x4*)(mixw + (size_t)row * D_ + ch * 8) = w; }
    asm volatile("s_waitcnt lgkmcnt(0)\n\ts_barrier" ::: "memory"); }
}
namespace mx {
using att::bf16x8; using att::s16x4; using att::f32x16; using att::lds_cptr;
#define MX_MFMA(a, b, c) __builtin_amdgcn_mfma_f32_32x32x16_bf16(a, b, c, 0, 0, 0)
__device__ __forceinline__ void dma_k_tile(const bf16_t* src, unsigned ldsaddr, int lane, int wid) { att::glds16(src + (size_t)lane * 64 + wid * 8, (unsigned)__builtin_amdgcn_readfirstlane(ldsaddr + wid * 1024)); }
__device__ __forceinline__ void dma_v_tile(const bf16_t* src, unsigned ldsaddr, int lane, int wid) { att::glds16(src + (size_t)(16 * (wid & 3) + (lane >> 2)) * 64 + (wid >> 2) * 32 + (lane & 3) * 8, (unsigned)__builtin_amdgcn_readfirstlane(ldsaddr + wid * 1024)); }
__device__ __forceinline__ int vlane_off(int lane) { return ((lane >> 4) & 1) * 32 + (lane & 3) * 8 + (4 * (lane >> 5) + ((lane & 15) >> 2)) * 64; }
__device__ __forceinline__ bf16x8 vfrag(lds_cptr vp, int i) { const s16x4 lo = att::vtr(vp + (i >> 2) * 4096 + (i & 3) * 1024), hi = att::vtr(vp + (i >> 2) * 4096 + (i & 3) * 1024 + 512);
  return (bf16x8){lo[0], lo[1], lo[2], lo[3], hi[0], hi[1], hi[2], hi[3]}; }
__device__ __forceinline__ bf16x8 kfrag(lds_cptr kp, int d0, int n) { return *(const __attribute__((address_space(3))) bf16x8*)(kp + d0 * 2048 + n * 512); }
#define MX_WAIT_ALL() asm volatile("s_waitcnt vmcnt(0) lgkmcnt(0)\n\ts_barrier" ::: "memory")
__device__ __forceinline__ float loggamma2(int h) { return log2f(1.f - exp2f(-5.f - (float)h)); }

__device__ __forceinline__ void ret_kv_unit(const Cx& cx, const P& p, int u, char* lds) {
  const int tid = cx.tid, lane = tid & 63, r32 = lane & 31, hi = lane >> 5, wid = cx.wv;
  const int bh = u >> 5, cp = u & 31, b = bh / 6, h = bh % 6;
  const size_t r0 = (size_t)b * T_ + cp * 256;
  const bf16_t* HB = (const bf16_t*)(p.ws + OFF_HB);
  const bf16_t* Kp = HB + ((size_t)(6 + h) * M_ + r0) * 64; const bf16_t* Vp = HB + ((size_t)(12 + h) * M_ + r0) * 64;
  const unsigned lds0 = (unsigned)(uintptr_t)lds;
#pragma unroll
  for (int i = 0; i < 4; ++i) { dma_v_tile(Vp + (size_t)i * 4096, lds0 + i * 8192, lane, wid); dma_v_tile(Kp + (size_t)i * 4096, lds0 + 32768 + i * 8192, lane, wid); }
  MX_WAIT_ALL();
  const int ch = wid >> 2, eb = (wid >> 1) & 1, db = wid & 1;
  f32x16 acc = f32x16{};
#pragma unroll
  for (int kt = 0; kt < 2; ++kt) { const lds_cptr vv = (lds_cptr)(uintptr_t)(lds0 + (ch * 2 + kt) * 8192) + vlane_off(lane), vk = vv + 32768;
#pragma unroll
    for (int ks = 0; ks < 4; ++ks) acc = MX_MFMA(vfrag(vv, 4 * eb + ks), vfrag(vk, 4 * db + ks), acc); }
  const float sc = exp2f(127.f * loggamma2(h));
  float* ST = (float*)(p.ws + OFF_RS) + ((size_t)bh * 64 + cp * 2 + ch) * 4096;
#pragma unroll
  for (int r = 0; r < 16; ++r) ST[(32 * eb + att::crow(r, hi)) * 64 + 32 * db + r32] = acc[r] * sc;
  MX_WAIT_ALL();
}
__device__ __forceinline__ void ret_scan(const Cx& cx, const P& p) {
  const float* __restrict__ ST = (const float*)(p.ws + OFF_RS); bf16_t* __restrict__ RT = (bf16_t*)(p.ws + OFF_RT);
  for (int i = cx.bid * NTHR + cx.tid; i < 12 * 4096; i += cx.G * NTHR) {
    const int bh = i >> 12, ed = i & 4095, h = bh % 6; const float lg = loggamma2(h), cd = exp2f(128.f * lg), g1 = exp2f(lg);
    const size_t o0 = (size_t)bh * 64 * 4096 + ed;
    float R = 0.f;
#pragma unroll
    for (int c0 = 0; c0 < 64; c0 += 16) {
      float kv[16];
#pragma unroll
      for (int k = 0; k < 16; ++k) kv[k] = ST[o0 + (size_t)(c0 + k) * 4096];
#pragma unroll
      for (int k = 0; k < 16; ++k) { RT[o0 + (size_t)(c0 + k) * 4096] = f2bf(R * g1); R = cd * R + kv[k]; }
    }
  }
}
__device__ __forceinline__ void ret_out_unit(const Cx& cx, const P& p, int u, char* lds) {
  const int tid = cx.tid, lane = tid & 63, r32 = lane & 31, hi = lane >> 5, wid = cx.wv;
  const int bh = u >> 5, cp = u & 31, b = bh / 6, h = bh % 6;
  const size_t r0 = (size_t)b * T_ + cp * 256;
  const bf16_t* HB = (const bf16_t*)(p.ws + OFF_HB);
  const bf16_t* Qp = HB + ((size_t)(0 + h) * M_ + r0) * 64; const bf16_t* Kp = HB + ((size_t)(6 + h) * M_ + r0) * 64;
  const bf16_t* Vp = HB + ((size_t)(12 + h) * M_ + r0) * 64; const bf16_t* Gp = HB + ((size_t)(18 + h) * M_ + r0) * 64;
  const unsigned lds0 = (unsigned)(uintptr_t)lds;
#pragma unroll
  for (int i = 0; i < 4; ++i) { dma_k_tile(Kp + (size_t)i * 4096, lds0 + i * 8192, lane, wid); dma_v_tile(Vp + (size_t)i * 4096, lds0 + 32768 + i * 8192, lane, wid); }
  const int ch = wid >> 2, rt = wid & 3, rw = ch * 128 + rt * 32;
  bf16x8 qr[4], rtf[2][4];
  const bf16_t* RT = (const bf16_t*)(p.ws + OFF_RT) + ((size_t)bh * 64 + cp * 2 + ch) * 4096;
#pragma unroll
  for (int d0 = 0; d0 < 4; ++d0) qr[d0] = *reinterpret_cast<const bf16x8*>(Qp + (size_t)(rw + r32) * 64 + d0 * 16 + hi * 8);
#pragma unroll
  for (int eb = 0; eb < 2; ++eb)
#pragma unroll
    for (int ks = 0; ks < 4; ++ks) rtf[eb][ks] = *reinterpret_cast<const bf16x8*>(RT + (size_t)(32 * eb + r32) * 64 + 16 * ks + 8 * hi);
  u32x4 gwv[4];
#pragma unroll
  for (int i = 0; i < 4; ++i) gwv[i] = *(const u32x4*)(Gp + (size_t)(rw + i * 8 + (lane >> 3)) * 64 + (lane & 7) * 8);
  MX_WAIT_ALL();
  f32x16 o[2]; o[0] = f32x16{}; o[1] = f32x16{};
  const f32x16 zero16 = f32x16{};
  const int n = rt * 32 + r32;
  for (int kt = 0; kt <= (rt >> 1); ++kt) {
    const int tile = ch * 2 + kt;
    const lds_cptr kp = (lds_cptr)(uintptr_t)(lds0 + tile * 8192) + hi * 1024 + r32 * 16;
    f32x16 p0 = MX_MFMA(kfrag(kp, 0, 0), qr[0], zero16), p1 = MX_MFMA(kfrag(kp, 0, 1), qr[0], zero16);
#pragma unroll
    for (int d0 = 1; d0 < 4; ++d0) { p0 = MX_MFMA(kfrag(kp, d0, 0), qr[d0], p0); p1 = MX_MFMA(kfrag(kp, d0, 1), qr[d0], p1); }
    if (kt == (rt >> 1)) {
#pragma unroll
      for (int r = 0; r < 16; ++r) { const int m = 64 * kt + att::crow(r, hi); if (m > n) p0[r] = 0.f; if (m + 32 > n) p1[r] = 0.f; }
    }
    u32x4 pw0, pw1, pw2, pw3;
    pw0 = (u32x4){att::cvtpk(p0[0], p0[1]), att::cvtpk(p0[2], p0[3]), att::cvtpk(p0[4], p0[5]), att::cvtpk(p0[6], p0[7])};
    pw1 = (u32x4){att::cvtpk(p0[8], p0[9]), att::cvtpk(p0[10], p0[11]), att::cvtpk(p0[12], p0[13]), att::cvtpk(p0[14], p0[15])};
    pw2 = (u32x4){att::cvtpk(p1[0], p1[1]), att::cvtpk(p1[2], p1[3]), att::cvtpk(p1[4], p1[5]), att::cvtpk(p1[6], p1[7])};
    pw3 = (u32x4){att::cvtpk(p1[8], p1[9]), att::cvtpk(p1[10], p1[11]), att::cvtpk(p1[12], p1[13]), att::cvtpk(p1[14], p1[15])};
    const lds_cptr vp = (lds_cptr)(uintptr_t)(lds0 + 32768 + tile * 8192) + vlane_off(lane);
#pragma unroll
    for (int d0 = 0; d0 < 2; ++d0) {
      o[d0] = MX_MFMA(__builtin_bit_cast(bf16x8, pw0), vfrag(vp, 4 * d0 + 0), o[d0]); o[d0] = MX_MFMA(__builtin_bit_cast(bf16x8, pw1), vfrag(vp, 4 * d0 + 1), o[d0]);
      o[d0] = MX_MFMA(__builtin_bit_cast(bf16x8, pw2), vfrag(vp, 4 * d0 + 2), o[d0]); o[d0] = MX_MFMA(__builtin_bit_cast(bf16x8, pw3), vfrag(vp, 4 * d0 + 3), o[d0]); }
  }
#pragma unroll
  for (int eb = 0; eb < 2; ++eb)
#pragma unroll
    for (int ks = 0; ks < 4; ++ks) o[eb] = MX_MFMA(qr[ks], rtf[eb][ks], o[eb]);
  float* stg = (float*)(lds + 65536) + wid * 2048;
#pragma unroll
  for (int r = 0; r < 16; ++r) { const int orow = att::crow(r, hi); stg[orow * 64 + r32] = o[0][r]; stg[orow * 64 + 32 + r32] = o[1][r]; }
  asm volatile("s_waitcnt lgkmcnt(0)" ::: "memory");
  bf16_t* mix = (bf16_t*)(p.ws + OFF_MIX) + (r0 + rw) * D_ + h * 64;
#pragma unroll
  for (int i = 0; i < 4; ++i) { const int row = i * 8 + (lane >> 3), c8 = lane & 7;
    const f32x4 a0 = *(const f32x4*)(stg + row * 64 + c8 * 8), a1 = *(const f32x4*)(stg + row * 64 + c8 * 8 + 4);
    float ss = (a0[0] * a0[0] + a0[1] * a0[1]) + (a0[2] * a0[2] + a0[3] * a0[3]) + (a1[0] * a1[0] + a1[1] * a1[1]) + (a1[2] * a1[2] + a1[3] * a1[3]);
    ss += __shfl_xor(ss, 1); ss += __shfl_xor(ss, 2); ss += __shfl_xor(ss, 4);
    const float rs = rsqrtf(ss * (1.f / 64.f) + EPS);
    const u32x4 gw = gwv[i];
    float gv[8] = {__uint_as_float(gw.x << 16), __uint_as_float(gw.x & 0xffff0000u), __uint_as_float(gw.y << 16), __uint_as_float(gw.y & 0xffff0000u),
                   __uint_as_float(gw.z << 16), __uint_as_float(gw.z & 0xffff0000u), __uint_as_float(gw.w << 16), __uint_as_float(gw.w & 0xffff0000u)};
    float ov[8] = {a0[0], a0[1], a0[2], a0[3], a1[0], a1[1], a1[2], a1[3]};
#pragma unroll
    for (int k = 0; k < 8; ++k) ov[k] = ov[k] * rs * (gv[k] * sigmoidf(gv[k]));
    u32x4 w; w.x = pk2(ov[0], ov[1]); w.y = pk2(ov[2], ov[3]); w.z = pk2(ov[4], ov[5]); w.w = pk2(ov[6], ov[7]);
    *(u32x4*)(mix + (size_t)row * D_ + c8 * 8) = w; }
  MX_WAIT_ALL();
}
__device__ __forceinline__ void gmlp_unit(const Cx& cx, const P& p, int layer, int u, char* lds) {
  const int tid = cx.tid, lane = tid & 63, r32 = lane & 31, hi = lane >> 5, wid = cx.wv;
  const int g = u & 3, bc = u >> 2; const size_t r0 = (size_t)bc * 128;
  const bf16_t* HB = (const bf16_t*)(p.ws + OFF_HB);
  const bf16_t* Up = HB + ((size_t)(42 + g) * M_ + r0) * 64; const bf16_t* Vp = HB + ((size_t)(46 + g) * M_ + r0) * 64;
  const unsigned lds0 = (unsigned)(uintptr_t)lds;
  dma_v_tile(Vp, lds0, lane, wid); dma_v_tile(Vp + 4096, lds0 + 8192, lane, wid);
  const int rt = wid & 3, dh = wid >> 2;
  const bf16_t* Wr = (const bf16_t*)(p.ws + OFF_WSB) + ((size_t)(layer * 4 + g) * 128 + rt * 32 + r32) * 128;
  u32x4 uwv[2]; float bsv[2];
#pragma unroll
  for (int i = 0; i < 2; ++i) { const int t = rt * 32 + i * 16 + (lane >> 2); uwv[i] = *(const u32x4*)(Up + (size_t)t * 64 + dh * 32 + (lane & 3) * 8); bsv[i] = p.gm_b[(layer * 4 + g) * 128 + t]; }
  MX_WAIT_ALL();
  f32x16 acc = f32x16{};
  for (int ks = 0; ks < 2 * rt + 2; ++ks) {
    const uint2 alo = *(const uint2*)(Wr + 16 * ks + 4 * hi), ahi = *(const uint2*)(Wr + 16 * ks + 8 + 4 * hi);
    const u32x4 aw = (u32x4){alo.x, alo.y, ahi.x, ahi.y};
    const lds_cptr vp = (lds_cptr)(uintptr_t)(lds0 + (ks >> 2) * 8192) + vlane_off(lane);
    acc = MX_MFMA(__builtin_bit_cast(bf16x8, aw), vfrag(vp, 4 * dh + (ks & 3)), acc);
  }
  float* stg = (float*)(lds + 16384) + wid * 1024;
#pragma unroll
  for (int r = 0; r < 16; ++r) stg[att::crow(r, hi) * 32 + r32] = acc[r];
  asm volatile("s_waitcnt lgkmcnt(0)" ::: "memory");
  bf16_t* mix = (bf16_t*)(p.ws + OFF_MIX) + (r0 + rt * 32) * D_ + 768 + g * 64 + dh * 32;
#pragma unroll
  for (int i = 0; i < 2; ++i) { const int row = i * 16 + (lane >> 2), c8 = lane & 3, t = rt * 32 + row;
    const f32x4 a0 = *(const f32x4*)(stg + row * 32 + c8 * 8), a1 = *(const f32x4*)(stg + row * 32 + c8 * 8 + 4);
    const float bias = bsv[i];
    const u32x4 uw = uwv[i];
    u32x4 w; w.x = pk2(__uint_as_float(uw.x << 16) * (a0[0] + bias), __uint_as_float(uw.x & 0xffff0000u) * (a0[1] + bias));
    w.y = pk2(__uint_as_float(uw.y << 16) * (a0[2] + bias), __uint_as_float(uw.y & 0xffff0000u) * (a0[3] + bias));
    w.z = pk2(__uint_as_float(uw.z << 16) * (a1[0] + bias), __uint_as_float(uw.z & 0xffff0000u) * (a1[1] + bias));
    w.w = pk2(__uint_as_float(uw.w << 16) * (a1[2] + bias), __uint_as_float(uw.w & 0xffff0000u) * (a1[3] + bias));
    *(u32x4*)(mix + (size_t)row * D_ + c8 * 8) = w; }
  MX_WAIT_ALL();
}
__device__ __forceinline__ void cmp_unit(const Cx& cx, const P& p, int layer, int u, char* lds) {
  const int tid = cx.tid, lane = tid & 63, r32 = lane & 31, hi = lane >> 5, wid = cx.wv;
  const int nt = u & 15, bgj = u >> 4, bg = bgj >> 1, j = bgj & 1, b = bg >> 1, g = bg & 1;
  const int nrow = min(nt * 32 + r32, 510);
  const bf16_t* xf = (const bf16_t*)(p.ws + OFF_HB) + ((size_t)(30 + j * 2 + g) * M_ + (size_t)b * T_) * 64 + (size_t)nrow * 1024;
  const bf16_t* W1T = (const bf16_t*)(p.ws + OFF_W1T) + (size_t)(layer * 2 + j) * 64 * 2048;
  f32x16 acc[2]; acc[0] = f32x16{}; acc[1] = f32x16{};
#pragma unroll 4
  for (int ks = 0; ks < 16; ++ks) { const int i0 = 256 * wid + 16 * ks + 8 * hi;
    const bf16x8 bx = *reinterpret_cast<const bf16x8*>(xf + i0);
    const bf16x8 a0 = *reinterpret_cast<const bf16x8*>(W1T + (size_t)r32 * 2048 + i0), a1 = *reinterpret_cast<const bf16x8*>(W1T + (size_t)(32 + r32) * 2048 + i0);
    acc[0] = MX_MFMA(a0, bx, acc[0]); acc[1] = MX_MFMA(a1, bx, acc[1]); }
  float* red = (float*)lds;
#pragma unroll
  for (int fb = 0; fb < 2; ++fb)
#pragma unroll
    for (int r = 0; r < 16; ++r) red[((wid * 2 + fb) * 16 + r) * 64 + lane] = acc[fb][r];
  MX_WAIT_ALL();
  if (wid == 0) {
    const float* c1 = (const float*)(p.ws + OFF_C1) + (layer * 2 + j) * 64;
    bf16x8 hb[2][2];
#pragma unroll
    for (int fb = 0; fb < 2; ++fb) { float hv[16];
#pragma unroll
      for (int r = 0; r < 16; ++r) { float a = c1[32 * fb + att::crow(r, hi)];
#pragma unroll
        for (int w = 0; w < 8; ++w) a += red[((w * 2 + fb) * 16 + r) * 64 + lane];
        hv[r] = gelu_tanh(a); }
#pragma unroll
      for (int s2 = 0; s2 < 2; ++s2) { const u32x4 w = (u32x4){att::cvtpk(hv[8 * s2], hv[8 * s2 + 1]), att::cvtpk(hv[8 * s2 + 2], hv[8 * s2 + 3]), att::cvtpk(hv[8 * s2 + 4], hv[8 * s2 + 5]), att::cvtpk(hv[8 * s2 + 6], hv[8 * s2 + 7])};
        hb[fb][s2] = __builtin_bit_cast(bf16x8, w); } }
    const float* w2 = p.cmp_w2 + (size_t)(layer * 2 + j) * 4096;
    f32x16 oc[2]; oc[0] = f32x16{}; oc[1] = f32x16{};
#pragma unroll
    for (int eb = 0; eb < 2; ++eb)
#pragma unroll
      for (int fb = 0; fb < 2; ++fb)
#pragma unroll
        for (int s2 = 0; s2 < 2; ++s2) { float wv[8];
#pragma unroll
          for (int jj = 0; jj < 8; ++jj) wv[jj] = w2[(32 * fb + 16 * s2 + 8 * (jj >> 2) + 4 * hi + (jj & 3)) * 64 + 32 * eb + r32];
          const u32x4 aw = (u32x4){pk2(wv[0], wv[1]), pk2(wv[2], wv[3]), pk2(wv[4], wv[5]), pk2(wv[6], wv[7])};
          oc[eb] = MX_MFMA(__builtin_bit_cast(bf16x8, aw), hb[fb][s2], oc[eb]); }
    if (j == 0) { float ss = 0.f;
#pragma unroll
      for (int eb = 0; eb < 2; ++eb)
#pragma unroll
        for (int r = 0; r < 16; ++r) ss += oc[eb][r] * oc[eb][r];
      ss += __shfl_xor(ss, 32);
      const float rs = rsqrtf(ss * (1.f / 64.f) + EPS);
#pragma unroll
      for (int eb = 0; eb < 2; ++eb)
#pragma unroll
        for (int r = 0; r < 16; ++r) oc[eb][r] *= rs * p.k_gain[(layer * 3 + 0) * 64 + 32 * eb + att::crow(r, hi)]; }
    bf16_t* dst = (bf16_t*)(p.ws + (j == 0 ? OFF_KC : OFF_VC)) + ((size_t)bg * 512 + nt * 32 + r32) * 64;
    const bool real = (nt * 32 + r32) < 511;
    if (real) {
#pragma unroll
      for (int eb = 0; eb < 2; ++eb)
#pragma unroll
        for (int r = 0; r < 16; ++r) dst[32 * eb + att::crow(r, hi)] = f2bf(oc[eb][r]); }
  }
  MX_WAIT_ALL();
}
#undef MX_MFMA
}

__device__ __forceinline__ void ph_mix1(const Cx& cx, const P& p, int layer, char* lds, int rank, int nranks) {
  for (int item = rank; item < 128 + 384; item += nranks) {
    Cx c2 = cx; c2.tid = cx.wv * 64 + lane_id(); asm volatile("" : "+v"(c2.tid));
    if (item < 128) mx::cmp_unit(c2, p, layer, item, lds); else mx::ret_kv_unit(c2, p, item - 128, lds);
  }
}
__device__ __forceinline__ void ph_mix2(const Cx& cx, const P& p, int layer, char* lds) {
  for (int u = cx.bid; u < 256; u += cx.G) { Cx c2 = cx; c2.tid = cx.wv * 64 + lane_id(); asm volatile("" : "+v"(c2.tid)); topk_unit(c2, p, u, lds); }
  { Cx c3 = cx; c3.bid = cx.G - 1 - cx.bid; mx::ret_scan(c3, p); }
  if (layer == 0) convert_weights(p, (LAS unsigned char*)lds, cx.wv, lane_id(), cx.bid * 8 + cx.wv, cx.G * 8, 6400, 8576);
}
__device__ __forceinline__ void ph_mix3(const Cx& cx, const P& p, int layer, char* lds) {
  const int nconv = (layer == 0) ? 148 : 0;
  unsigned* ctr = (unsigned*)(p.ws + OFF_CTR) + layer * 64;
  int* slot = (int*)(lds + 131072);
  for (;;) {
    __syncthreads();
    if (cx.wv == 0 && lane_id() == 0) *slot = (int)atomicAdd(ctr, 1u);
    __syncthreads();
    const int item = __builtin_amdgcn_readfirstlane(*slot);
    if (item >= 384 + 384 + 512 + nconv) break;
    Cx c2 = cx; c2.tid = cx.wv * 64 + lane_id(); asm volatile("" : "+v"(c2.tid));
    if (item < 384) nsa_unit(c2, p, item, lds); else if (item < 768) mx::ret_out_unit(c2, p, item - 384, lds);
    else if (item < 1280) mx::gmlp_unit(c2, p, layer, item - 768, lds);
    else { const int c0 = 1664 + (item - 1280) * 32; convert_weights(p, (LAS unsigned char*)lds, cx.wv, lane_id(), cx.wv, 8, c0, min(c0 + 32, 6400)); }
  }
}
typedef unsigned gu32_t;
#define XB_TMO      128
#define XB_XCNT(j)  (256  + 64 * (j))
#define XB_XSUB(j)  (1280 + 64 * (j))
#define XB_XGEN(j)  (2304 + 64 * (j))
#define XB_TOP      3328
#define XB_TOPGEN   3392
#define XCD_BAR_WORDS 3456
#define XB_SPIN_CAP (1u << 18)

__device__ __forceinline__ unsigned xb_ld(unsigned* p)              { return __hip_atomic_load(p, __ATOMIC_RELAXED, __HIP_MEMORY_SCOPE_AGENT); }
__device__ __forceinline__ unsigned xb_add(unsigned* p, unsigned v) { return __hip_atomic_fetch_add(p, v, __ATOMIC_RELAXED, __HIP_MEMORY_SCOPE_AGENT); }
__device__ __forceinline__ unsigned xb_xcc_id() { return (unsigned)__builtin_amdgcn_s_getreg((3 << 11) | 20) & 0xFu; }
#define XB_SPIN(cond, bar) do { unsigned _sp = 0; while (cond) { __builtin_amdgcn_s_sleep(1); \
    if ((++_sp & 255u) == 0u) { if (xb_ld(&(bar)[XB_TMO])) break; if (_sp > XB_SPIN_CAP) { atomicAdd(&(bar)[XB_TMO], 1u); break; } } } } while (0)

struct XcdBarrier {
    unsigned* bar; unsigned x;
    volatile LAS unsigned* st;
    int wv;
};

__device__ __forceinline__ XcdBarrier xcd_barrier_post(unsigned* bar, volatile LAS unsigned* st, int wv) {
    XcdBarrier b; b.bar = bar; b.x = xb_xcc_id(); b.st = st; b.wv = wv;
    if (wv == 0 && lane_id() == 0) (void)xb_add(&bar[XB_XCNT(b.x)], 1u);
    return b;
}
__device__ __forceinline__ void xcd_barrier_complete(unsigned* bar, unsigned x, unsigned& nloc, unsigned& nx) {
    const unsigned G = gridDim.x * gridDim.y * gridDim.z;
    unsigned sum, cnt, mine, sp = 0u;
    for (;;) {
        sum = 0u; cnt = 0u; mine = 0u;
#pragma unroll
        for (unsigned j = 0; j < 16; ++j) { const unsigned c = xb_ld(&bar[XB_XCNT(j)]); sum += c; cnt += (c > 0u) ? 1u : 0u; mine = (j == x) ? c : mine; }
        if (sum == G) break;
        __builtin_amdgcn_s_sleep(1);
        if ((++sp & 255u) == 0u) { if (xb_ld(&bar[XB_TMO])) break; if (sp > XB_SPIN_CAP) { atomicAdd(&bar[XB_TMO], 1u); break; } }
    }
    nloc = mine > 0u ? mine : 1u; nx = cnt > 0u ? cnt : 1u;
}

__device__ __forceinline__ void xcd_barrier(const XcdBarrier& b) {
    asm volatile("s_waitcnt vmcnt(0)" ::: "memory");
    __syncthreads();
    if (b.wv == 0 && lane_id() == 0) {
        unsigned* bar = b.bar;
        __builtin_amdgcn_s_waitcnt(0);
        unsigned nloc = b.st[0], nx = b.st[1];
        if (nloc == 0u) { xcd_barrier_complete(bar, b.x, nloc, nx); b.st[0] = nloc; b.st[1] = nx; }
        const unsigned old = xb_add(&bar[XB_XSUB(b.x)], 1u);
        const unsigned gen = old / nloc;
        if (old + 1u == (gen + 1u) * nloc) {
            __builtin_amdgcn_fence(__ATOMIC_RELEASE, "agent");
            asm volatile("s_waitcnt vmcnt(0)" ::: "memory");
            const unsigned og = xb_add(&bar[XB_TOP], 1u);
            const unsigned tg = og / nx;
            if (og + 1u == (tg + 1u) * nx) xb_add(&bar[XB_TOPGEN], 1u);
            else XB_SPIN(xb_ld(&bar[XB_TOPGEN]) == tg, bar);
            __builtin_amdgcn_fence(__ATOMIC_ACQUIRE, "agent");
            xb_add(&bar[XB_XGEN(b.x)], 1u);
            asm volatile("s_waitcnt vmcnt(0)" ::: "memory");
        } else {
            XB_SPIN(xb_ld(&bar[XB_XGEN(b.x)]) == gen, bar);
            __builtin_amdgcn_fence(__ATOMIC_ACQUIRE, "agent");
            asm volatile("s_waitcnt vmcnt(0)" ::: "memory");
        }
    }
    __syncthreads();
}

__global__ void __launch_bounds__(NTHR, 2) k_mega(P pk) {
  extern __shared__ __attribute__((aligned(16))) unsigned char lds_raw[];
  LAS unsigned char* lds = (LAS unsigned char*)lds_raw;
  float* sm = (float*)lds_raw;
  const int wave_s = __builtin_amdgcn_readfirstlane((int)threadIdx.x >> 6);
  { volatile LAS unsigned* bst = (volatile LAS unsigned*)(lds + 131072 + 64);
    if (threadIdx.x < 2) bst[threadIdx.x] = 0u;
    __syncthreads();
    (void)xcd_barrier_post((unsigned*)(pk.ws + OFF_BAR), bst, wave_s); }
#define GSYNC() do { kargp_t kb_ = (kargp_t)__builtin_amdgcn_kernarg_segment_ptr(); asm volatile("" : "+s"(kb_)); XcdBarrier xb_; xb_.bar = (unsigned*)(kb_->ws + OFF_BAR); xb_.x = xb_xcc_id(); \
    xb_.st = (volatile LAS unsigned*)(lds + 131072 + 64); xb_.wv = wave_s; xcd_barrier(xb_); } while (0)
#define LOADP(p, k) do { p.x = k->x; p.attn_norm = k->attn_norm; p.w_in = k->w_in; p.w_out = k->w_out; p.q_gain = k->q_gain; p.k_gain = k->k_gain; p.cmp_pe = k->cmp_pe; p.cmp_w1 = k->cmp_w1; p.cmp_w2 = k->cmp_w2; \
    p.gm_ws = k->gm_ws; p.gm_b = k->gm_b; p.ffn_norm = k->ffn_norm; p.w_gu = k->w_gu; p.w_down = k->w_down; p.rel_bias = k->rel_bias; p.out = k->out; p.ws = k->ws; } while (0)
  typedef const __attribute__((address_space(4))) P* kargp_t;
#define PB Cx cx; P p; { int t_ = wave_s * 64 + lane_id(), b_ = blockIdx.x; kargp_t k_ = (kargp_t)__builtin_amdgcn_kernarg_segment_ptr(); asm volatile("" : "+v"(t_), "+s"(b_), "+s"(k_)); LOADP(p, k_); cx.tid = t_; cx.bid = b_; cx.G = gridDim.x; cx.wv = wave_s; }
  { PB; ph_prologue(cx, p, lds); }
  GSYNC();
#pragma unroll 1
  for (int layer = 0; layer < 2; ++layer) {
    { PB; pg8::Gemm g{(const bf16_t*)(p.ws + OFF_XB), (const bf16_t*)(p.ws + OFF_WIN) + (size_t)layer * NPROJ * D_, M_, 3072, D_}; pg8::StaticOrder S; S.init(M_, 3072, cx.G, cx.bid);
      EpiProj E{(const float*)(p.ws + OFF_SSQ), (bf16_t*)(p.ws + OFF_HB), (float*)(p.ws + OFF_GATES), (const float2*)(p.ws + OFF_ROPE), p.q_gain + layer * 64, p.k_gain + layer * 192};
      pg8::gemm_phase<EpiProj, pg8::StaticOrder, PG8_ALIGN, PG8_SP2>(lds, g, S, E, cx.tid); }
    GSYNC();
    { PB; if (cx.bid < 64) {
        pg8::Gemm g2{(const bf16_t*)(p.ws + OFF_XB), (const bf16_t*)(p.ws + OFF_WIN) + (size_t)layer * NPROJ * D_, M_, NPROJ, D_}; pg8::OneUnit S2{cx.bid, 12, true};
        EpiProj E{(const float*)(p.ws + OFF_SSQ), (bf16_t*)(p.ws + OFF_HB), (float*)(p.ws + OFF_GATES), (const float2*)(p.ws + OFF_ROPE), p.q_gain + layer * 64, p.k_gain + layer * 192};
        pg8::gemm_phase<EpiProj, pg8::OneUnit, false, PG8_SP2>(lds, g2, S2, E, cx.tid);
      } else ph_mix1(cx, p, layer, (char*)lds_raw, cx.bid - 64, cx.G - 64); }
    GSYNC();
    { PB; ph_mix2(cx, p, layer, (char*)lds_raw); } GSYNC();
    { PB; ph_mix3(cx, p, layer, (char*)lds_raw); } GSYNC();
    { PB; pg8::Gemm g{(const bf16_t*)(p.ws + OFF_MIX), (const bf16_t*)(p.ws + OFF_WO) + (size_t)layer * D_ * D_, M_, D_, D_}; pg8::StaticOrder S; S.init(M_, D_, cx.G, cx.bid);
      EpiRes E{(layer == 0) ? p.x : nullptr, nullptr, (bf16_t*)(p.ws + OFF_XB), (float*)(p.ws + OFF_SSQ)};
      pg8::gemm_phase<EpiRes, pg8::StaticOrder, PG8_ALIGN, PG8_SP2>(lds, g, S, E, cx.tid); }
    GSYNC();
    { PB; pg8::Gemm g{(const bf16_t*)(p.ws + OFF_XB), (const bf16_t*)(p.ws + OFF_WGU) + (size_t)layer * 2 * DFF * D_, M_, 2 * DFF, D_}; pg8::StaticOrder S; S.init(M_, 2 * DFF, cx.G, cx.bid);
      EpiGU E{(const float*)(p.ws + OFF_SSQ), (bf16_t*)(p.ws + OFF_ACT)};
      pg8::gemm_phase<EpiGU, pg8::StaticOrder, PG8_ALIGN, PG8_SP2>(lds, g, S, E, cx.tid);
      { const int c0 = (cx.G > 128) ? 128 : 0; if (layer == 0 && cx.bid >= c0) convert_weights(p, lds, cx.wv, cx.tid & 63, (cx.bid - c0) * 8 + cx.wv, (cx.G - c0) * 8, 8576, 12800); } }
    GSYNC();
    { PB; pg8::Gemm g{(const bf16_t*)(p.ws + OFF_ACT), (const bf16_t*)(p.ws + OFF_WD) + (size_t)layer * D_ * DFF, M_, D_, DFF}; pg8::StaticOrder S; S.init(M_, D_, cx.G, cx.bid);
      EpiRes E{nullptr, (layer == 1) ? p.out : nullptr, (bf16_t*)(p.ws + OFF_XB), (float*)(p.ws + OFF_SSQ)};
      pg8::gemm_phase<EpiRes, pg8::StaticOrder, PG8_ALIGN, PG8_SP2>(lds, g, S, E, cx.tid); }
    GSYNC();
  }
}

extern "C" void kernel_launch(void* const* d_in, const int* in_sizes, int n_in, void* d_out, int out_size, void* d_ws, size_t ws_size, hipStream_t stream) {
  P p{};
  p.x = (const float*)d_in[0]; p.attn_norm = (const float*)d_in[1]; p.w_in = (const float*)d_in[2]; p.w_out = (const float*)d_in[3];
  p.q_gain = (const float*)d_in[4]; p.k_gain = (const float*)d_in[5]; p.cmp_pe = (const float*)d_in[6]; p.cmp_w1 = (const float*)d_in[7];
  p.cmp_w2 = (const float*)d_in[8]; p.gm_ws = (const float*)d_in[9]; p.gm_b = (const float*)d_in[10]; p.ffn_norm = (const float*)d_in[11];
  p.w_gu = (const float*)d_in[12]; p.w_down = (const float*)d_in[13]; p.rel_bias = (const float*)d_in[14];
  p.out = (float*)d_out; p.ws = (unsigned char*)d_ws;
  static int grid = 0;
  if (!grid) {
    (void)hipFuncSetAttribute((const void*)k_mega, hipFuncAttributeMaxDynamicSharedMemorySize, LDS_BYTES);
    int dev = 0, cus = 0, per_cu = 0;
    (void)hipGetDevice(&dev);
    (void)hipDeviceGetAttribute(&cus, hipDeviceAttributeMultiprocessorCount, dev);
    (void)hipOccupancyMaxActiveBlocksPerMultiprocessor(&per_cu, (const void*)k_mega, NTHR, LDS_BYTES);
    if (per_cu < 1) per_cu = 1;
    grid = cus;
  }
  (void)hipMemsetAsync((char*)d_ws + OFF_BAR, 0, 16384, stream);
  void* args[] = {&p};
  hipError_t e = hipLaunchCooperativeKernel((const void*)k_mega, dim3(grid), dim3(NTHR), args, LDS_BYTES, stream);
  if (e != hipSuccess) fprintf(stderr, "cooperative launch failed: %s (grid %d)\n", hipGetErrorString(e), grid);
}
```

Measured before the change: 1.402 ms.

## Replace grid barrier before mix2 with per-unit counters and prefetch next-pass keys

Removes the grid-wide sync between the mix1 and mix2 phases. Compressed-key producers and retention KV-state producers now publish completion through atomic counters, and topk units and the retention scan spin-wait on those counters, so work can start as soon as its own inputs are ready. It also hardcodes the mix2 work assignment by block id, prefetches the next NSA pass's first K tiles into LDS while the current pass finishes, and pre-permutes cmp_w2 into bf16 fragment order in the prologue. The gelu reduction is spread across all waves instead of wave 0. Risks: the spin-waits have a timeout that silently proceeds, the hardcoded mapping assumes a specific grid size (at least 256 blocks), and correctness depends on relaxed atomics plus vmcnt waits for memory ordering.

```diff
diff --git a/kernel.hip b/kernel.hip
--- a/kernel.hip
+++ b/kernel.hip
@@ -182,6 +182,9 @@
 
 struct Cx { int tid, bid, G, wv; };
 __device__ __forceinline__ int lane_id() { int l; asm volatile("v_mbcnt_lo_u32_b32 %0, -1, 0\n\tv_mbcnt_hi_u32_b32 %0, -1, %0" : "=v"(l)); return l; }
+__device__ __forceinline__ void hand_publish(unsigned* cnt) { asm volatile("s_waitcnt vmcnt(0)" ::: "memory"); __hip_atomic_fetch_add(cnt, 1u, __ATOMIC_RELAXED, __HIP_MEMORY_SCOPE_AGENT); }
+__device__ __forceinline__ void hand_wait(unsigned* cnt, unsigned need) { unsigned sp = 0; while (__hip_atomic_load(cnt, __ATOMIC_RELAXED, __HIP_MEMORY_SCOPE_AGENT) < need) { __builtin_amdgcn_s_sleep(4); if (++sp > (1u << 22)) break; }
+  asm volatile("" ::: "memory"); }
 struct P {
   const float *x, *attn_norm, *w_in, *w_out, *q_gain, *k_gain, *cmp_pe, *cmp_w1, *cmp_w2, *gm_ws, *gm_b, *ffn_norm, *w_gu, *w_down, *rel_bias;
   float* out; unsigned char* ws;
@@ -209,6 +212,7 @@
 constexpr size_t OFF_W1T = 245 * MiB;
 constexpr size_t OFF_C1 = 246 * MiB;
 constexpr size_t OFF_WSB = 246 * MiB + 65536;
+constexpr size_t OFF_W2F = 247 * MiB + 65536;
 constexpr size_t OFF_BTAB = 247 * MiB;
 
 constexpr int LDS_BYTES = 147456;
@@ -422,7 +426,7 @@
     sa = wave_sum(sa); sb = wave_sum(sb);
     if (lane < 16) { ssq[(size_t)r * 16 + lane] = (lane == 0) ? sa : 0.f; if (r2 < M_) ssq[(size_t)r2 * 16 + lane] = (lane == 0) ? sb : 0.f; }
   }
-  if (cx.bid == 0 && tid < 128) ((unsigned*)(p.ws + OFF_CTR))[tid] = 0u;
+  if (cx.bid == 0) for (int i = tid; i < 1024; i += NTHR) ((unsigned*)(p.ws + OFF_CTR))[i] = 0u;
   for (int it = gw; it < 256; it += NGW) { const int mj = it >> 6, vb = (it >> 5) & 1, kb = it & 31;
     transpose_item(p.cmp_w1 + (size_t)mj * 2048 * 64, 2048, 64, nullptr, (bf16_t*)(p.ws + OFF_W1T) + (size_t)mj * 64 * 2048, vb * 32, vb * 32, 32, kb * 64, scr, lane); }
   for (int it = gw; it < 256; it += NGW) { const int mj = it >> 6, f = it & 63; const float* w1 = p.cmp_w1 + (size_t)mj * 2048 * 64 + f; const float* pe = p.cmp_pe + (size_t)mj * 2048;
@@ -432,6 +436,9 @@
     if (k < 115) v = (k == 0) ? -1e30f : p.rel_bias[t5_bucket(k - 1) * 6 + hd] * 1.4426950408889634f;
     else if (k >= 128 && k < 642) { const int kk = k - 128; v = (kk == 0 || kk == 513) ? -1e30f : p.rel_bias[t5_bucket(kk - 1) * 6 + hd] * 1.4426950408889634f; }
     ((float*)(p.ws + OFF_BTAB))[i] = v; }
+  for (int i = cx.bid * NTHR + tid; i < 4 * 4096; i += cx.G * NTHR) {
+    const int mj = i >> 12, jj = i & 7, ln = (i >> 3) & 63, s2 = (i >> 9) & 1, fb = (i >> 10) & 1, eb = (i >> 11) & 1, r32_ = ln & 31, hi_ = ln >> 5;
+    ((bf16_t*)(p.ws + OFF_W2F))[i] = f2bf(p.cmp_w2[(size_t)mj * 4096 + (32 * fb + 16 * s2 + 8 * (jj >> 2) + 4 * hi_ + (jj & 3)) * 64 + 32 * eb + r32_]); }
   for (int i = cx.bid * NTHR + tid; i < 2 * 4 * 128 * 128; i += cx.G * NTHR) { const int tt = (i >> 7) & 127, ss = i & 127; ((bf16_t*)(p.ws + OFF_WSB))[i] = (ss <= tt) ? f2bf(p.gm_ws[i]) : (bf16_t)0; }
   float2* tab = (float2*)(p.ws + OFF_ROPE);
   for (int i = cx.bid * NTHR + tid; i < T_ * 32; i += cx.G * NTHR) {
@@ -476,7 +483,7 @@
 
 template <int MODE>
 __device__ __forceinline__ void nsa_pass(const int tid, const bf16_t* Qrows, const bf16_t* __restrict__ Kt0, const bf16_t* __restrict__ Vt0, const int NT, const int dq, const float b31,
-                                         const float* gate, char* lds, const bool first) {
+                                         const float* gate, char* lds, const bool first, const bool preK = false, const bf16_t* __restrict__ nextK = nullptr) {
   constexpr int S = (MODE == 2) ? 16 : 1, IMAX = (MODE == 1) ? 512 : 113; constexpr float REF = 8.f;
   const int lane = tid & 63, r32 = lane & 31, hi = lane >> 5; const int wid = __builtin_amdgcn_readfirstlane(tid >> 6);
   const bf16_t* Qw = Qrows + (size_t)(wid * QBLK) * 64;
@@ -490,7 +497,7 @@
 #define DMA_V(t, slot) glds16(vsrc + (size_t)(t) * KVBLK * 64, (unsigned)__builtin_amdgcn_readfirstlane(vdst + (slot)))
   const lds_cptr vp0 = (lds_cptr)(uintptr_t)lds0 + LDS_V + ((lane >> 4) & 1) * 32 + (lane & 3) * 8 + (4 * hi + ((lane & 15) >> 2)) * 64;
   const lds_cptr kp0 = (lds_cptr)(uintptr_t)lds0 + LDS_K + hi * 1024 + r32 * 16;
-  DMA_K(0, 0); DMA_V(0, 0); DMA_K(1, SLOTB);
+  if (!preK) { DMA_K(0, 0); DMA_V(0, 0); DMA_K(1, SLOTB); } else { DMA_V(0, 0); }
   bf16x8 qr[4];
 #pragma unroll
   for (int d0 = 0; d0 < 4; ++d0) qr[d0] = *reinterpret_cast<const bf16x8*>(&Qw[(size_t)r32 * 64 + d0 * 16 + hi * 8]);
@@ -503,8 +510,7 @@
 #define ROT() do { sl_prev = sl_cur; sl_cur = sl_next; sl_next = (sl_next == 2 * SLOTB) ? 0 : sl_next + SLOTB; } while (0)
 #define EX(v) __builtin_amdgcn_exp2f((v) + nmh)
 #define SELBIT(t) ((MODE == 0) ? (((selw[(t)] >> r32) & 1u) != 0u) : true)
-  DMA_K(2, 2 * SLOTB);
-  WAIT_BAR(3);
+  if (!preK) { DMA_K(2, 2 * SLOTB); WAIT_BAR(3); } else { WAIT_BAR(1); }
   _Pragma("unroll") for (int d0 = 0; d0 < 4; ++d0) kload2(kf, kp0, d0);
   pA0 = MFMA(kf[0], qr[0], zero16); pA1 = MFMA(kf[1], qr[0], zero16); pA0 = MFMA(kf[2], qr[1], pA0); pA1 = MFMA(kf[3], qr[1], pA1);
   pA0 = MFMA(kf[4], qr[2], pA0); pA1 = MFMA(kf[5], qr[2], pA1); pA0 = MFMA(kf[6], qr[3], pA0); pA1 = MFMA(kf[7], qr[3], pA1);
@@ -558,6 +564,8 @@
     STEP(pB0, pB1, pA0, pA1, t, true, (t + 3 < NT), (t + 1 < NT), (t + 1 < NT));         ENDW(t);     ROT();
     STEP(pA0, pA1, pB0, pB1, t + 1, true, (t + 4 < NT), (t + 2 < NT), (t + 2 < NT));     ENDW(t + 1); ROT();
   }
+  if (nextK) { const bf16_t* nk = nextK + (size_t)lane * 64 + wid * 8;
+    glds16(nk, (unsigned)__builtin_amdgcn_readfirstlane(kdst)); glds16(nk + 4096, (unsigned)__builtin_amdgcn_readfirstlane(kdst + SLOTB)); glds16(nk + 8192, (unsigned)__builtin_amdgcn_readfirstlane(kdst + 2 * SLOTB)); }
   STEP(pB0, pB1, pA0, pA1, NT - 1, true, false, false, false);
   { float sacc = pB0[0] + pB0[1];
 #pragma unroll
@@ -612,16 +620,19 @@
 }
 
 #define L2E 1.4426950408889634f
-__device__ __forceinline__ void topk_unit(const Cx& cx, const P& p, int u, char* lds) {
+__device__ __forceinline__ void topk_unit(const Cx& cx, const P& p, int layer, int u, char* lds) {
   using att::bf16x8; using att::f32x16;
   const int tid = cx.tid, lane = tid & 63, r32 = lane & 31, hi = lane >> 5, wid = cx.wv, grp = wid & 3, half = wid >> 2;
   const int qb = 63 - (u >> 2), bg = u & 3, b = bg >> 1, g = bg & 1, q0 = qb * 128;
   const int ntile64 = ((((q0 + 127) >> 4) + 1) + 63) >> 6;
+  if (tid == 0) hand_wait((unsigned*)(p.ws + OFF_CTR) + 512 + layer * 64 + bg * 16, 16u);
+  __syncthreads();
   const bf16_t* KCb = (const bf16_t*)(p.ws + OFF_KC) + (size_t)bg * 512 * 64;
   const unsigned lds0 = (unsigned)(uintptr_t)lds;
   constexpr int L_IMP = 65536, L_LSUM = 131072 + 1024, L_TAB = 139264;
-  for (int i = tid; i < ntile64 * 512; i += NTHR) { const int n = i >> 3, c = i & 7;
-    *(u32x4*)(lds + (n >> 6) * 8192 + c * 1024 + (n & 63) * 16) = *(const u32x4*)(KCb + (size_t)n * 64 + c * 8); }
+  for (int i = tid; i < ntile64 * 512; i += NTHR) { const int n = i >> 3, c = i & 7; const unsigned long long* q8 = (const unsigned long long*)(KCb + (size_t)n * 64 + c * 8);
+    const unsigned long long a = __hip_atomic_load(q8, __ATOMIC_RELAXED, __HIP_MEMORY_SCOPE_AGENT), b2 = __hip_atomic_load(q8 + 1, __ATOMIC_RELAXED, __HIP_MEMORY_SCOPE_AGENT);
+    *(u32x4*)(lds + (n >> 6) * 8192 + c * 1024 + (n & 63) * 16) = (u32x4){(unsigned)a, (unsigned)(a >> 32), (unsigned)b2, (unsigned)(b2 >> 32)}; }
   float* tabw = (float*)(lds + L_TAB);
   for (int i = tid; i < 3 * 115; i += NTHR) { const int h = i / 115, k = i % 115; tabw[i] = ((const float*)(p.ws + OFF_BTAB))[(g * 3 + h) * 768 + k]; }
   float* impw = (float*)(lds + L_IMP) + wid * 2048;
@@ -752,13 +763,15 @@
       if (32 * w4 < nblk) { for (int j = 0; j < 32; ++j) { const unsigned long long bal = __ballot((w >> j) & 1u); if (lane == 0) sw[32 * w4 + j] = (unsigned)bal; } } } }
   const float* btab = (const float*)(p.ws + OFF_BTAB) + head * 768;
   if (tid < 115) tabw[tid] = btab[tid];
-  att::nsa_pass<0>(tid, Qrows, HB + ((size_t)(34 + g) * M_ + rowb) * 64, HB + ((size_t)(36 + g) * M_ + rowb) * 64, 4 * qb + 4, q0, b31, gate0 + 1, lds, true);
+  const int t0w = (qb >= 2) ? 4 * qb - 8 : 0;
+  const bf16_t* Kwin = HB + ((size_t)(38 + g) * M_ + rowb + 64 * t0w) * 64; const bf16_t* Kcmp = (const bf16_t*)(p.ws + OFF_KC) + (size_t)(b * 2 + g) * 512 * 64;
+  att::nsa_pass<0>(tid, Qrows, HB + ((size_t)(34 + g) * M_ + rowb) * 64, HB + ((size_t)(36 + g) * M_ + rowb) * 64, 4 * qb + 4, q0, b31, gate0 + 1, lds, true, false, Kwin);
   for (int i = tid; i < 514; i += NTHR) tabw[i] = btab[128 + i];
   { const int t0 = (qb >= 2) ? 4 * qb - 8 : 0;
-    att::nsa_pass<1>(tid, Qrows, HB + ((size_t)(38 + g) * M_ + rowb + 64 * t0) * 64, HB + ((size_t)(40 + g) * M_ + rowb + 64 * t0) * 64, 4 * qb + 4 - t0, q0 - 64 * t0, b31, gate0 + 2, lds, false); }
+    att::nsa_pass<1>(tid, Qrows, HB + ((size_t)(38 + g) * M_ + rowb + 64 * t0) * 64, HB + ((size_t)(40 + g) * M_ + rowb + 64 * t0) * 64, 4 * qb + 4 - t0, q0 - 64 * t0, b31, gate0 + 2, lds, false, true, Kcmp); }
   if (tid < 115) tabw[tid] = btab[tid];
   { const int nt = (qb < 16) ? 4 : (qb < 24) ? 6 : 8;
-    att::nsa_pass<2>(tid, Qrows, (const bf16_t*)(p.ws + OFF_KC) + (size_t)(b * 2 + g) * 512 * 64, (const bf16_t*)(p.ws + OFF_VC) + (size_t)(b * 2 + g) * 512 * 64, nt, q0 - 31, b31, gate0, lds, false); }
+    att::nsa_pass<2>(tid, Qrows, (const bf16_t*)(p.ws + OFF_KC) + (size_t)(b * 2 + g) * 512 * 64, (const bf16_t*)(p.ws + OFF_VC) + (size_t)(b * 2 + g) * 512 * 64, nt, q0 - 31, b31, gate0, lds, false, true, nullptr); }
   { const float* stg = (const float*)(lds + att::LDS_OST) + wid * 2048;
     bf16_t* mixw = (bf16_t*)(p.ws + OFF_MIX) + (rowb + q0 + wid * 32) * D_ + 384 + head * 64;
 #pragma unroll
@@ -780,7 +793,7 @@
 #define MX_WAIT_ALL() asm volatile("s_waitcnt vmcnt(0) lgkmcnt(0)\n\ts_barrier" ::: "memory")
 __device__ __forceinline__ float loggamma2(int h) { return log2f(1.f - exp2f(-5.f - (float)h)); }
 
-__device__ __forceinline__ void ret_kv_unit(const Cx& cx, const P& p, int u, char* lds) {
+__device__ __forceinline__ void ret_kv_unit(const Cx& cx, const P& p, int layer, int u, char* lds) {
   const int tid = cx.tid, lane = tid & 63, r32 = lane & 31, hi = lane >> 5, wid = cx.wv;
   const int bh = u >> 5, cp = u & 31, b = bh / 6, h = bh % 6;
   const size_t r0 = (size_t)b * T_ + cp * 256;
@@ -799,8 +812,9 @@
   const float sc = exp2f(127.f * loggamma2(h));
   float* ST = (float*)(p.ws + OFF_RS) + ((size_t)bh * 64 + cp * 2 + ch) * 4096;
 #pragma unroll
-  for (int r = 0; r < 16; ++r) ST[(32 * eb + att::crow(r, hi)) * 64 + 32 * db + r32] = acc[r] * sc;
+  for (int r = 0; r < 16; ++r) __hip_atomic_store(ST + (32 * eb + att::crow(r, hi)) * 64 + 32 * db + r32, acc[r] * sc, __ATOMIC_RELAXED, __HIP_MEMORY_SCOPE_AGENT);
   MX_WAIT_ALL();
+  if (tid == 0) hand_publish((unsigned*)(p.ws + OFF_CTR) + 768 + layer * 64);
 }
 __device__ __forceinline__ void ret_scan(const Cx& cx, const P& p) {
   const float* __restrict__ ST = (const float*)(p.ws + OFF_RS); bf16_t* __restrict__ RT = (bf16_t*)(p.ws + OFF_RT);
@@ -812,7 +826,7 @@
     for (int c0 = 0; c0 < 64; c0 += 16) {
       float kv[16];
 #pragma unroll
-      for (int k = 0; k < 16; ++k) kv[k] = ST[o0 + (size_t)(c0 + k) * 4096];
+      for (int k = 0; k < 16; ++k) kv[k] = __hip_atomic_load(ST + o0 + (size_t)(c0 + k) * 4096, __ATOMIC_RELAXED, __HIP_MEMORY_SCOPE_AGENT);
 #pragma unroll
       for (int k = 0; k < 16; ++k) { RT[o0 + (size_t)(c0 + k) * 4096] = f2bf(R * g1); R = cd * R + kv[k]; }
     }
@@ -933,8 +947,12 @@
   const int nrow = min(nt * 32 + r32, 510);
   const bf16_t* xf = (const bf16_t*)(p.ws + OFF_HB) + ((size_t)(30 + j * 2 + g) * M_ + (size_t)b * T_) * 64 + (size_t)nrow * 1024;
   const bf16_t* W1T = (const bf16_t*)(p.ws + OFF_W1T) + (size_t)(layer * 2 + j) * 64 * 2048;
+  bf16x8 w2f[2][2][2];
+  if (wid == 0) { const bf16_t* wf = (const bf16_t*)(p.ws + OFF_W2F) + (size_t)(layer * 2 + j) * 4096 + lane * 8;
+#pragma unroll
+    for (int q = 0; q < 8; ++q) w2f[q >> 2][(q >> 1) & 1][q & 1] = *reinterpret_cast<const bf16x8*>(wf + q * 512); }
   f32x16 acc[2]; acc[0] = f32x16{}; acc[1] = f32x16{};
-#pragma unroll 4
+#pragma unroll 8
   for (int ks = 0; ks < 16; ++ks) { const int i0 = 256 * wid + 16 * ks + 8 * hi;
     const bf16x8 bx = *reinterpret_cast<const bf16x8*>(xf + i0);
     const bf16x8 a0 = *reinterpret_cast<const bf16x8*>(W1T + (size_t)r32 * 2048 + i0), a1 = *reinterpret_cast<const bf16x8*>(W1T + (size_t)(32 + r32) * 2048 + i0);
@@ -945,31 +963,32 @@
 #pragma unroll
     for (int r = 0; r < 16; ++r) red[((wid * 2 + fb) * 16 + r) * 64 + lane] = acc[fb][r];
   MX_WAIT_ALL();
+  {
+    const float* c1 = (const float*)(p.ws + OFF_C1) + (layer * 2 + j) * 64;
+    const int fb = wid >> 2, r0 = 4 * (wid & 3);
+#pragma unroll
+    for (int rr = 0; rr < 4; ++rr) { const int r = r0 + rr; float a = c1[32 * fb + att::crow(r, hi)];
+#pragma unroll
+      for (int w = 0; w < 8; ++w) a += red[((w * 2 + fb) * 16 + r) * 64 + lane];
+      red[16384 + (fb * 16 + r) * 64 + lane] = gelu_tanh(a); } }
+  MX_WAIT_ALL();
   if (wid == 0) {
-    const float* c1 = (const float*)(p.ws + OFF_C1) + (layer * 2 + j) * 64;
     bf16x8 hb[2][2];
 #pragma unroll
-    for (int fb = 0; fb < 2; ++fb) { float hv[16];
-#pragma unroll
-      for (int r = 0; r < 16; ++r) { float a = c1[32 * fb + att::crow(r, hi)];
-#pragma unroll
-        for (int w = 0; w < 8; ++w) a += red[((w * 2 + fb) * 16 + r) * 64 + lane];
-        hv[r] = gelu_tanh(a); }
-#pragma unroll
-      for (int s2 = 0; s2 < 2; ++s2) { const u32x4 w = (u32x4){att::cvtpk(hv[8 * s2], hv[8 * s2 + 1]), att::cvtpk(hv[8 * s2 + 2], hv[8 * s2 + 3]), att::cvtpk(hv[8 * s2 + 4], hv[8 * s2 + 5]), att::cvtpk(hv[8 * s2 + 6], hv[8 * s2 + 7])};
-        hb[fb][s2] = __builtin_bit_cast(bf16x8, w); } }
-    const float* w2 = p.cmp_w2 + (size_t)(layer * 2 + j) * 4096;
+    for (int fb = 0; fb < 2; ++fb)
+#pragma unroll
+      for (int s2 = 0; s2 < 2; ++s2) { float hv[8];
+#pragma unroll
+        for (int k = 0; k < 8; ++k) hv[k] = red[16384 + (fb * 16 + 8 * s2 + k) * 64 + lane];
+        const u32x4 w = (u32x4){att::cvtpk(hv[0], hv[1]), att::cvtpk(hv[2], hv[3]), att::cvtpk(hv[4], hv[5]), att::cvtpk(hv[6], hv[7])};
+        hb[fb][s2] = __builtin_bit_cast(bf16x8, w); }
     f32x16 oc[2]; oc[0] = f32x16{}; oc[1] = f32x16{};
 #pragma unroll
     for (int eb = 0; eb < 2; ++eb)
 #pragma unroll
       for (int fb = 0; fb < 2; ++fb)
 #pragma unroll
-        for (int s2 = 0; s2 < 2; ++s2) { float wv[8];
-#pragma unroll
-          for (int jj = 0; jj < 8; ++jj) wv[jj] = w2[(32 * fb + 16 * s2 + 8 * (jj >> 2) + 4 * hi + (jj & 3)) * 64 + 32 * eb + r32];
-          const u32x4 aw = (u32x4){pk2(wv[0], wv[1]), pk2(wv[2], wv[3]), pk2(wv[4], wv[5]), pk2(wv[6], wv[7])};
-          oc[eb] = MX_MFMA(__builtin_bit_cast(bf16x8, aw), hb[fb][s2], oc[eb]); }
+        for (int s2 = 0; s2 < 2; ++s2) oc[eb] = MX_MFMA(w2f[eb][fb][s2], hb[fb][s2], oc[eb]);
     if (j == 0) { float ss = 0.f;
 #pragma unroll
       for (int eb = 0; eb < 2; ++eb)
@@ -987,7 +1006,11 @@
 #pragma unroll
       for (int eb = 0; eb < 2; ++eb)
 #pragma unroll
-        for (int r = 0; r < 16; ++r) dst[32 * eb + att::crow(r, hi)] = f2bf(oc[eb][r]); }
+        for (int r4 = 0; r4 < 4; ++r4)
+        { const unsigned long long w = (unsigned long long)pk2(oc[eb][4 * r4], oc[eb][4 * r4 + 1]) | ((unsigned long long)pk2(oc[eb][4 * r4 + 2], oc[eb][4 * r4 + 3]) << 32);
+          unsigned long long* q8 = (unsigned long long*)(dst + 32 * eb + att::crow(4 * r4, hi));
+          if (j == 0) __hip_atomic_store(q8, w, __ATOMIC_RELAXED, __HIP_MEMORY_SCOPE_AGENT); else *q8 = w; } }
+    if (j == 0) { asm volatile("s_waitcnt vmcnt(0)" ::: "memory"); if (lane == 0) hand_publish((unsigned*)(p.ws + OFF_CTR) + 512 + layer * 64 + bg * 16); }
   }
   MX_WAIT_ALL();
 }
@@ -997,12 +1020,14 @@
 __device__ __forceinline__ void ph_mix1(const Cx& cx, const P& p, int layer, char* lds, int rank, int nranks) {
   for (int item = rank; item < 128 + 384; item += nranks) {
     Cx c2 = cx; c2.tid = cx.wv * 64 + lane_id(); asm volatile("" : "+v"(c2.tid));
-    if (item < 128) mx::cmp_unit(c2, p, layer, item, lds); else mx::ret_kv_unit(c2, p, item - 128, lds);
+    if (item < 128) mx::cmp_unit(c2, p, layer, item, lds); else mx::ret_kv_unit(c2, p, layer, item - 128, lds);
   }
 }
 __device__ __forceinline__ void ph_mix2(const Cx& cx, const P& p, int layer, char* lds) {
-  for (int u = cx.bid; u < 256; u += cx.G) { Cx c2 = cx; c2.tid = cx.wv * 64 + lane_id(); asm volatile("" : "+v"(c2.tid)); topk_unit(c2, p, u, lds); }
-  { Cx c3 = cx; c3.bid = cx.G - 1 - cx.bid; mx::ret_scan(c3, p); }
+  const int u0 = (cx.bid < 64) ? 192 + cx.bid : cx.bid - 64;
+  for (int u = u0; u < 256; u += 256) { Cx c2 = cx; c2.tid = cx.wv * 64 + lane_id(); asm volatile("" : "+v"(c2.tid)); topk_unit(c2, p, layer, u, lds); }
+  if (cx.bid >= 160) { if (cx.wv == 0 && lane_id() == 0) hand_wait((unsigned*)(p.ws + OFF_CTR) + 768 + layer * 64, 384u); __syncthreads();
+    Cx c3 = cx; c3.bid = cx.bid - 160; c3.G = 96; mx::ret_scan(c3, p); }
   if (layer == 0) convert_weights(p, (LAS unsigned char*)lds, cx.wv, lane_id(), cx.bid * 8 + cx.wv, cx.G * 8, 6400, 8576);
 }
 __device__ __forceinline__ void ph_mix3(const Cx& cx, const P& p, int layer, char* lds) {
@@ -1119,7 +1144,6 @@
         EpiProj E{(const float*)(p.ws + OFF_SSQ), (bf16_t*)(p.ws + OFF_HB), (float*)(p.ws + OFF_GATES), (const float2*)(p.ws + OFF_ROPE), p.q_gain + layer * 64, p.k_gain + layer * 192};
         pg8::gemm_phase<EpiProj, pg8::OneUnit, false, PG8_SP2>(lds, g2, S2, E, cx.tid);
       } else ph_mix1(cx, p, layer, (char*)lds_raw, cx.bid - 64, cx.G - 64); }
-    GSYNC();
     { PB; ph_mix2(cx, p, layer, (char*)lds_raw); } GSYNC();
     { PB; ph_mix3(cx, p, layer, (char*)lds_raw); } GSYNC();
     { PB; pg8::Gemm g{(const bf16_t*)(p.ws + OFF_MIX), (const bf16_t*)(p.ws + OFF_WO) + (size_t)layer * D_ * D_, M_, D_, D_}; pg8::StaticOrder S; S.init(M_, D_, cx.G, cx.bid);
```

Result: no change. 1.379 ms (-1.6%).
